# Optimization experiments

Hardware: AMD Instinct MI355X
Metric: run time of the kernel (lower is better)

## Reference

```python
"""One inference step (DEPTH layers) of a hybrid decoder with parallel head groups.

Each layer:
  h = RMSNorm(x)
  [q | f | i | g | u] = h @ w_in                         (one combined input projection)
  head group A (HGRN2, 4 heads, key dim 128, value dim 128):
      f_t = lb + (1-lb)*sigmoid(f), S_t = diag(f_t) S_{t-1} + (1-f_t) outer i_t,
      o_t = S_t^T silu(q_t); per-head RMSNorm; output gate sigmoid(g)
  head group B (multi-scale causal pooling, 4 channel groups, windows 2/4/8/16):
      trailing mean over the window (cumulative-sum form) minus the token,
      per-group linear map, per-channel scale
  x = x + concat(A, B) @ w_out                            (one output projection)
  x = x + CrossAttn(RMSNorm(x), memory K/V)               (4 heads over 256 memory tokens)
  x = x + SwiGLU(RMSNorm(x))
final RMSNorm.

Inputs:
  x_prompt    (BATCH, SEQ, D_MODEL)          positions 0..SEQ-1
  x_sample    (DEC_BATCH, DEC_SEQ, D_MODEL)  positions PAST_LEN..PAST_LEN+DEC_SEQ-1
  mem_prompt  (BATCH, 256, D_MODEL)
  state_hgrn  (DEPTH, DEC_BATCH, 4, 128, 128)   HGRN2 recurrent matrix state
  state_pool  (DEPTH, DEC_BATCH, 15, 512)       last 15 pooling-input rows
  cache_mem_k (DEPTH, DEC_BATCH, 256, 4, 256)   memory keys
  cache_mem_v (DEPTH, DEC_BATCH, 256, 4, 256)   memory values
  weights (leading DEPTH axis; hgrn_lb is a shared (DEPTH+1, 512) table)

Returns the tuple
  (y_prompt        (BATCH, SEQ, D_MODEL),
   y_sample        (DEC_BATCH, DEC_SEQ, D_MODEL),
   new_hgrn_prompt (DEPTH, BATCH, 4, 128, 128),
   new_pool_prompt (DEPTH, BATCH, 15, 512),
   new_mem_k_prompt(DEPTH, BATCH, 256, 4, 256),
   new_mem_v_prompt(DEPTH, BATCH, 256, 4, 256),
   new_hgrn_sample (DEPTH, DEC_BATCH, 4, 128, 128),
   new_pool_sample (DEPTH, DEC_BATCH, 15, 512))
"""
import jax, jax.numpy as jnp
from jax import lax

D_MODEL = 1024
BATCH = 8
SEQ = 2048
DEPTH = 1
DEC_BATCH = 128
DEC_SEQ = 1
PAST_LEN = 16384

MIX_WIDTH = D_MODEL
HGRN_WIDTH = MIX_WIDTH // 2
HGRN_HEADS = 4
HGRN_DK = HGRN_WIDTH // HGRN_HEADS
HGRN_DV = HGRN_WIDTH // HGRN_HEADS
HGRN_CHUNK = 64
POOL_WIDTH = MIX_WIDTH - HGRN_WIDTH
POOL_WINDOWS = (2, 4, 8, 16)
POOL_GROUPS = len(POOL_WINDOWS)
POOL_GROUP_DIM = POOL_WIDTH // POOL_GROUPS
POOL_STATE = max(POOL_WINDOWS) - 1
IN_PROJ = 4 * HGRN_WIDTH + POOL_WIDTH
MEM_LEN = 256
X_HEADS = 4
X_HEAD_DIM = D_MODEL // X_HEADS
D_FF = -(-8 * D_MODEL // (3 * 256)) * 256
EPS = 1e-6


def rmsnorm(x, g):
    xf = x.astype(jnp.float32)
    y = xf * lax.rsqrt(jnp.mean(xf * xf, axis=-1, keepdims=True) + EPS)
    return (y * g.astype(jnp.float32)).astype(x.dtype)


def hgrn2_chunked(q, k, v, logf, s0):
    """q, k, logf: (B, L, H, DK); v: (B, L, H, DV); s0: (B, H, DK, DV) float32.
    Per-token inclusive recurrence evaluated block-wise over chunks of C positions."""
    B, L, H, DK = q.shape
    DV = v.shape[-1]
    C = HGRN_CHUNK if L % HGRN_CHUNK == 0 else L
    n = L // C

    def chunks(a):
        return a.reshape(B, n, C, H, a.shape[-1]).transpose(1, 0, 3, 2, 4)

    causal = jnp.tril(jnp.ones((C, C), dtype=bool))
    mid = (C - 1) // 2

    def step(S, inp):
        qc, kc, vc, lc = inp
        b = jnp.cumsum(lc, axis=2)
        m = b[:, :, mid:mid + 1, :]
        inter = jnp.einsum('bhck,bhkv->bhcv', qc * jnp.exp(b), S)
        a = jnp.einsum('bhck,bhsk->bhcs', qc * jnp.exp(b - m), kc * jnp.exp(m - b))
        intra = jnp.einsum('bhcs,bhsv->bhcv', jnp.where(causal, a, 0.0), vc)
        b_end = b[:, :, -1:, :]
        S = jnp.exp(b_end[:, :, 0, :])[..., None] * S + jnp.einsum(
            'bhck,bhcv->bhkv', kc * jnp.exp(b_end - b), vc)
        return S, inter + intra

    S, o = lax.scan(step, s0, (chunks(q), chunks(k), chunks(v), chunks(logf)))
    return o.transpose(1, 0, 3, 2, 4).reshape(B, L, H, DV), S


def multiscale_pool(u, past, start_pos):
    """u: (B, L, POOL_WIDTH) new rows; past: (B, POOL_STATE, POOL_WIDTH) preceding rows
    (zeros before position 0). Trailing-window mean per channel group minus the token."""
    B, L, _ = u.shape
    P = POOL_STATE
    ext = jnp.concatenate([past.astype(jnp.float32), u.astype(jnp.float32)], axis=1)
    cs = jnp.concatenate([jnp.zeros((B, 1, POOL_WIDTH), jnp.float32),
                          jnp.cumsum(ext, axis=1)], axis=1)
    pos = start_pos + jnp.arange(L)
    outs = []
    for g, w in enumerate(POOL_WINDOWS):
        sl = slice(g * POOL_GROUP_DIM, (g + 1) * POOL_GROUP_DIM)
        hi = cs[:, P + 1:P + 1 + L, sl]
        lo = cs[:, P + 1 - w:P + 1 - w + L, sl]
        cnt = jnp.minimum(pos + 1, w).astype(jnp.float32)[None, :, None]
        outs.append((hi - lo) / cnt)
    return jnp.concatenate(outs, axis=-1) - u.astype(jnp.float32)


def mem_kv(mem, g, w_kv):
    B, M, _ = mem.shape
    kv = rmsnorm(mem, g) @ w_kv
    k, v = jnp.split(kv, 2, axis=-1)
    return (k.reshape(B, M, X_HEADS, X_HEAD_DIM), v.reshape(B, M, X_HEADS, X_HEAD_DIM))


def cross_attend(h, mk, mv, w_q, w_o):
    B, L, _ = h.shape
    q = (h @ w_q).reshape(B, L, X_HEADS, X_HEAD_DIM)
    s = jnp.einsum('blhd,bmhd->bhlm', q.astype(jnp.float32), mk.astype(jnp.float32)) * (X_HEAD_DIM ** -0.5)
    p = jax.nn.softmax(s, axis=-1)
    o = jnp.einsum('bhlm,bmhd->blhd', p, mv.astype(jnp.float32))
    return o.reshape(B, L, D_MODEL).astype(h.dtype) @ w_o


def run_trunk(x, s_hgrn, s_pool, mem_k, mem_v, start_pos, lb_all, g_mix, w_in, hgrn_norm,
              pool_mix, pool_scale, w_out, g_cross, w_cq, w_co, g_ffn, w_ffn_in, w_ffn_out, g_final):
    B, L, _ = x.shape
    new_h, new_p = [], []
    for l in range(DEPTH):
        h = rmsnorm(x, g_mix[l])
        proj = h @ w_in[l]
        qr, fr, ir, gr, u = jnp.split(
            proj, [HGRN_WIDTH, 2 * HGRN_WIDTH, 3 * HGRN_WIDTH, 4 * HGRN_WIDTH], axis=-1)
        lb = lb_all[l]
        zf = fr.astype(jnp.float32)
        logf = jnp.log(lb + (1.0 - lb) * jax.nn.sigmoid(zf))
        kk = (1.0 - lb) * jax.nn.sigmoid(-zf)
        qq = jax.nn.silu(qr.astype(jnp.float32))
        shp = (B, L, HGRN_HEADS, HGRN_DK)
        o, S = hgrn2_chunked(qq.reshape(shp), kk.reshape(shp),
                             ir.astype(jnp.float32).reshape(B, L, HGRN_HEADS, HGRN_DV),
                             logf.reshape(shp), s_hgrn[l].astype(jnp.float32))
        o = o * lax.rsqrt(jnp.mean(o * o, axis=-1, keepdims=True) + EPS)
        o = o * hgrn_norm[l].astype(jnp.float32).reshape(HGRN_HEADS, HGRN_DV)
        y_a = o.reshape(B, L, HGRN_WIDTH) * jax.nn.sigmoid(gr.astype(jnp.float32))
        new_h.append(S.astype(x.dtype))
        past = s_pool[l].astype(u.dtype)
        pooled = multiscale_pool(u, past, start_pos)
        y_b = jnp.einsum('blgc,gcd->blgd',
                         pooled.reshape(B, L, POOL_GROUPS, POOL_GROUP_DIM),
                         pool_mix[l].astype(jnp.float32)).reshape(B, L, POOL_WIDTH)
        y_b = y_b * pool_scale[l].astype(jnp.float32)
        new_p.append(jnp.concatenate([past, u], axis=1)[:, -POOL_STATE:].astype(x.dtype))
        x = x + jnp.concatenate([y_a, y_b], axis=-1).astype(x.dtype) @ w_out[l]
        x = x + cross_attend(rmsnorm(x, g_cross[l]), mem_k[l], mem_v[l], w_cq[l], w_co[l])
        a, bgate = jnp.split(rmsnorm(x, g_ffn[l]) @ w_ffn_in[l], 2, axis=-1)
        x = x + (jax.nn.silu(a) * bgate) @ w_ffn_out[l]
    return rmsnorm(x, g_final), jnp.stack(new_h), jnp.stack(new_p)


def setup_inputs(seed: int = 0) -> dict:
    key = jax.random.key(seed)
    ks = jax.random.split(key, 24)
    f32 = jnp.float32
    nrm = lambda k, s, sc: jax.random.normal(k, s, f32) * sc
    gain = lambda k, s: 1.0 + 0.02 * jax.random.normal(k, s, f32)
    return {
        "x_prompt": nrm(ks[0], (BATCH, SEQ, D_MODEL), 1.0),
        "x_sample": nrm(ks[1], (DEC_BATCH, DEC_SEQ, D_MODEL), 1.0),
        "mem_prompt": nrm(ks[2], (BATCH, MEM_LEN, D_MODEL), 1.0),
        "state_hgrn": nrm(ks[3], (DEPTH, DEC_BATCH, HGRN_HEADS, HGRN_DK, HGRN_DV), 0.3),
        "state_pool": nrm(ks[4], (DEPTH, DEC_BATCH, POOL_STATE, POOL_WIDTH), 1.0),
        "cache_mem_k": nrm(ks[5], (DEPTH, DEC_BATCH, MEM_LEN, X_HEADS, X_HEAD_DIM), 1.0),
        "cache_mem_v": nrm(ks[6], (DEPTH, DEC_BATCH, MEM_LEN, X_HEADS, X_HEAD_DIM), 1.0),
        "g_mix": gain(ks[7], (DEPTH, D_MODEL)),
        "w_in": nrm(ks[8], (DEPTH, D_MODEL, IN_PROJ), D_MODEL ** -0.5),
        "hgrn_lb": nrm(ks[9], (DEPTH + 1, HGRN_WIDTH), 0.1),
        "hgrn_norm": gain(ks[10], (DEPTH, HGRN_WIDTH)),
        "pool_mix": nrm(ks[11], (DEPTH, POOL_GROUPS, POOL_GROUP_DIM, POOL_GROUP_DIM), POOL_GROUP_DIM ** -0.5),
        "pool_scale": gain(ks[12], (DEPTH, POOL_WIDTH)),
        "w_out": nrm(ks[13], (DEPTH, MIX_WIDTH, D_MODEL), MIX_WIDTH ** -0.5),
        "g_mem": gain(ks[14], (DEPTH, D_MODEL)),
        "w_mem_kv": nrm(ks[15], (DEPTH, D_MODEL, 2 * D_MODEL), D_MODEL ** -0.5),
        "g_cross": gain(ks[16], (DEPTH, D_MODEL)),
        "w_cq": nrm(ks[17], (DEPTH, D_MODEL, D_MODEL), D_MODEL ** -0.5),
        "w_co": nrm(ks[18], (DEPTH, D_MODEL, D_MODEL), D_MODEL ** -0.5),
        "g_ffn": gain(ks[19], (DEPTH, D_MODEL)),
        "w_ffn_in": nrm(ks[20], (DEPTH, D_MODEL, 2 * D_FF), D_MODEL ** -0.5),
        "w_ffn_out": nrm(ks[21], (DEPTH, D_FF, D_MODEL), D_FF ** -0.5),
        "g_final": gain(ks[22], (D_MODEL,)),
    }


def reference(x_prompt, x_sample, mem_prompt, state_hgrn, state_pool, cache_mem_k, cache_mem_v,
              g_mix, w_in, hgrn_lb, hgrn_norm, pool_mix, pool_scale, w_out, g_mem, w_mem_kv,
              g_cross, w_cq, w_co, g_ffn, w_ffn_in, w_ffn_out, g_final):
    lb_all = jnp.cumsum(jax.nn.softmax(hgrn_lb.astype(jnp.float32), axis=0), axis=0)
    kv = [mem_kv(mem_prompt, g_mem[l], w_mem_kv[l]) for l in range(DEPTH)]
    new_mem_k = jnp.stack([p[0] for p in kv])
    new_mem_v = jnp.stack([p[1] for p in kv])
    s0_hgrn = jnp.zeros((DEPTH, BATCH, HGRN_HEADS, HGRN_DK, HGRN_DV), x_prompt.dtype)
    s0_pool = jnp.zeros((DEPTH, BATCH, POOL_STATE, POOL_WIDTH), x_prompt.dtype)
    y_prompt, hgrn_p, pool_p = run_trunk(
        x_prompt, s0_hgrn, s0_pool, new_mem_k, new_mem_v, 0, lb_all, g_mix, w_in, hgrn_norm,
        pool_mix, pool_scale, w_out, g_cross, w_cq, w_co, g_ffn, w_ffn_in, w_ffn_out, g_final)
    y_sample, hgrn_s, pool_s = run_trunk(
        x_sample, state_hgrn, state_pool, cache_mem_k, cache_mem_v, PAST_LEN, lb_all, g_mix, w_in,
        hgrn_norm, pool_mix, pool_scale, w_out, g_cross, w_cq, w_co, g_ffn, w_ffn_in, w_ffn_out, g_final)
    return (y_prompt, y_sample, hgrn_p, pool_p, new_mem_k, new_mem_v, hgrn_s, pool_s)
```

## Files before the change

kernel.hip:

```cpp
#include <hip/hip_runtime.h>
#include <hip/hip_cooperative_groups.h>
#include <cstdio>
#include <cstdint>
namespace cg = cooperative_groups;
namespace pg8 {
#define PG8_LAS __attribute__((address_space(3)))
typedef unsigned short bf16_t;
typedef short bf16x8 __attribute__((ext_vector_type(8)));
typedef float f32x4 __attribute__((ext_vector_type(4)));
typedef unsigned u32x4 __attribute__((ext_vector_type(4)));
constexpr int BM = 256, BK = 64, HALF = 128, HTB = HALF * BK * 2  , STAGE_BYTES = 8 * HTB, NXCD = 8, WGM = 8;

__host__ __device__ __forceinline__ int lds_byte(int r, int c) { const int st = (r >> 4) * 2 + (c >> 5), rr = r & 15, cc = c & 31, ob = rr * 64 + cc * 2; return st * 1024 + (ob ^ (((ob >> 9) & 1) << 5)); }
__host__ __device__ __forceinline__ void stage_rc(int b, int& R, int& C) { const int st = b / 1024, sb = b % 1024, swz = sb ^ (((sb >> 9) & 1) << 5); R = (st >> 1) * 16 + swz / 64; C = (st & 1) * 32 + (swz % 64) / 2; }
__host__ __device__ __forceinline__ int perm32(int rho) { const int n = rho >> 4, i = rho & 15; return 8 * (i >> 2) + 4 * n + (i & 3); }

struct Unit { int pm, pn; };
struct Gemm { const bf16_t* A; const bf16_t* Bt; int M, N, K; };

struct StaticOrder {
    int nM, nN, nwg, G, c;
    __host__ __device__ void init(int M, int N, int G_, int c_) { nM = M / BM; nN = N / BM; nwg = nM * nN; G = G_; c = c_; }
    __host__ __device__ bool next(int i, Unit& u) const {
        const long L = (long)i * G + c; if (L >= nwg) return false;
        int wgid = (int)L; { const int q = nwg / NXCD, r = nwg % NXCD, xcd = wgid % NXCD, off = wgid / NXCD; wgid = (xcd < r ? xcd * (q + 1) : r * (q + 1) + (xcd - r) * q) + off; }
        const int nig = WGM * nN, gid = wgid / nig, fm = gid * WGM, gsz = (nM - fm) < WGM ? (nM - fm) : WGM;
        u.pm = fm + ((wgid % nig) % gsz); u.pn = (wgid % nig) / gsz; return true;
    }
    __device__ __forceinline__ void a_ready(const Unit&) const {}
    __device__ __forceinline__ void done(const Unit&) const {}
};

__device__ __forceinline__ unsigned cvt_pk_bf16(float lo, float hi) { unsigned r; asm volatile("v_cvt_pk_bf16_f32 %0, %1, %2" : "=v"(r) : "v"(lo), "v"(hi)); return r; }
typedef unsigned u32x2 __attribute__((ext_vector_type(2)));
__device__ __forceinline__ float sigm(float z) { return 1.0f / (1.0f + __expf(-z)); }
constexpr float RMS_EPS = 1e-6f;

struct EpiInProj {
    static constexpr bool PERM = true, AFTER_DRAIN = false;
    bf16_t *QQ, *KK, *VV, *GG; float *LF, *UU; const float* lbraw;
    __device__ __forceinline__ void operator()(const f32x4 (&acc)[2][2][4][2], const Unit& u, int wr, int wc, int fr, int fq) const {
        const int seg = u.pn >> 1, colt = (u.pn & 1) * 256;
        const int row0 = u.pm * BM + wr * 64 + fr;
#pragma unroll
        for (int bj = 0; bj < 2; ++bj) {
            const int cs = colt + bj * HALF + wc * 32 + 8 * fq;
            float lb[8];
            if (seg == 1) {
#pragma unroll
                for (int j = 0; j < 8; ++j) { const float l0 = lbraw[cs + j], l1 = lbraw[512 + cs + j]; lb[j] = 1.0f / (1.0f + __expf(l1 - l0)); }
            } else {
#pragma unroll
                for (int j = 0; j < 8; ++j) lb[j] = 0.f;
            }
#pragma unroll
            for (int ai = 0; ai < 2; ++ai)
#pragma unroll
                for (int m = 0; m < 4; ++m) {
                    const size_t off = (size_t)(row0 + ai * HALF + m * 16) * 512 + cs;
                    const f32x4 v0 = acc[ai][bj][m][0], v1 = acc[ai][bj][m][1];
                    float z[8] = {v0[0], v0[1], v0[2], v0[3], v1[0], v1[1], v1[2], v1[3]};
                    if (seg == 0) {
#pragma unroll
                        for (int j = 0; j < 8; ++j) z[j] = z[j] * sigm(z[j]);
                        u32x4 w; w.x = cvt_pk_bf16(z[0], z[1]); w.y = cvt_pk_bf16(z[2], z[3]); w.z = cvt_pk_bf16(z[4], z[5]); w.w = cvt_pk_bf16(z[6], z[7]);
                        *(u32x4*)(QQ + off) = w;
                    } else if (seg == 1) {
                        float lf[8], kk[8];
#pragma unroll
                        for (int j = 0; j < 8; ++j) { const float e = __expf(-z[j]); const float sg = 1.0f / (1.0f + e); const float sgn = e / (1.0f + e);
                            lf[j] = __logf(lb[j] + (1.0f - lb[j]) * sg); kk[j] = (1.0f - lb[j]) * sgn; }
                        *(f32x4*)(LF + off) = (f32x4){lf[0], lf[1], lf[2], lf[3]}; *(f32x4*)(LF + off + 4) = (f32x4){lf[4], lf[5], lf[6], lf[7]};
                        u32x4 w; w.x = cvt_pk_bf16(kk[0], kk[1]); w.y = cvt_pk_bf16(kk[2], kk[3]); w.z = cvt_pk_bf16(kk[4], kk[5]); w.w = cvt_pk_bf16(kk[6], kk[7]);
                        *(u32x4*)(KK + off) = w;
                    } else if (seg == 2) {
                        u32x4 w; w.x = cvt_pk_bf16(z[0], z[1]); w.y = cvt_pk_bf16(z[2], z[3]); w.z = cvt_pk_bf16(z[4], z[5]); w.w = cvt_pk_bf16(z[6], z[7]);
                        *(u32x4*)(VV + off) = w;
                    } else if (seg == 3) {
#pragma unroll
                        for (int j = 0; j < 8; ++j) z[j] = sigm(z[j]);
                        u32x4 w; w.x = cvt_pk_bf16(z[0], z[1]); w.y = cvt_pk_bf16(z[2], z[3]); w.z = cvt_pk_bf16(z[4], z[5]); w.w = cvt_pk_bf16(z[6], z[7]);
                        *(u32x4*)(GG + off) = w;
                    } else {
                        *(f32x4*)(UU + off) = v0; *(f32x4*)(UU + off + 4) = v1;
                    }
                }
        }
    }
};

struct EpiMemKV {
    static constexpr bool PERM = true, AFTER_DRAIN = false;
    float *outK, *outV; bf16_t* KB;
    __device__ __forceinline__ void operator()(const f32x4 (&acc)[2][2][4][2], const Unit& u, int wr, int wc, int fr, int fq) const {
        const bool isk = u.pn < 4; float* o = isk ? outK : outV; const int colt = (u.pn & 3) * 256;
        const int row0 = u.pm * BM + wr * 64 + fr;
#pragma unroll
        for (int ai = 0; ai < 2; ++ai)
#pragma unroll
            for (int m = 0; m < 4; ++m)
#pragma unroll
                for (int bj = 0; bj < 2; ++bj) {
                    const size_t off = (size_t)(row0 + ai * HALF + m * 16) * 1024 + colt + bj * HALF + wc * 32 + 8 * fq;
                    const f32x4 v0 = acc[ai][bj][m][0], v1 = acc[ai][bj][m][1];
                    *(f32x4*)(o + off) = v0; *(f32x4*)(o + off + 4) = v1;
                    if (isk) { u32x4 w; w.x = cvt_pk_bf16(v0[0], v0[1]); w.y = cvt_pk_bf16(v0[2], v0[3]); w.z = cvt_pk_bf16(v1[0], v1[1]); w.w = cvt_pk_bf16(v1[2], v1[3]); *(u32x4*)(KB + off) = w; }
                }
    }
};

struct EpiBf16Scale {
    static constexpr bool PERM = true, AFTER_DRAIN = false;
    bf16_t* O; int ldc; const float* ss; float scale;
    __device__ __forceinline__ void operator()(const f32x4 (&acc)[2][2][4][2], const Unit& u, int wr, int wc, int fr, int fq) const {
        const int row0 = u.pm * BM + wr * 64 + fr;
#pragma unroll
        for (int ai = 0; ai < 2; ++ai)
#pragma unroll
            for (int m = 0; m < 4; ++m) {
                const int row = row0 + ai * HALF + m * 16;
                const float sc = ss ? scale * __builtin_amdgcn_rsqf(ss[row] * (1.0f / 1024.0f) + RMS_EPS) : scale;
#pragma unroll
                for (int bj = 0; bj < 2; ++bj) {
                    const size_t off = (size_t)row * ldc + u.pn * BM + bj * HALF + wc * 32 + 8 * fq;
                    const f32x4 v0 = acc[ai][bj][m][0] * sc, v1 = acc[ai][bj][m][1] * sc;
                    u32x4 w; w.x = cvt_pk_bf16(v0[0], v0[1]); w.y = cvt_pk_bf16(v0[2], v0[3]); w.z = cvt_pk_bf16(v1[0], v1[1]); w.w = cvt_pk_bf16(v1[2], v1[3]);
                    *(u32x4*)(O + off) = w;
                }
            }
    }
};

struct EpiResid {
    static constexpr bool PERM = true, AFTER_DRAIN = false;
    const float* baseP; const float* baseS; int base_rows;
    float* out; int out_rows;
    bf16_t* outb; float* ss;
    __device__ __forceinline__ void operator()(const f32x4 (&acc)[2][2][4][2], const Unit& u, int wr, int wc, int fr, int fq) const {
        const int row0 = u.pm * BM + wr * 64 + fr;
#pragma unroll
        for (int ai = 0; ai < 2; ++ai)
#pragma unroll
            for (int m = 0; m < 4; ++m) {
                const int row = row0 + ai * HALF + m * 16;
                const float* bp = row < 16384 ? baseP + (size_t)row * 1024 : baseS + (size_t)(row - 16384) * 1024;
                const bool bok = row < base_rows, ook = row < out_rows;
                float s = 0.f;
#pragma unroll
                for (int bj = 0; bj < 2; ++bj) {
                    const int col = u.pn * BM + bj * HALF + wc * 32 + 8 * fq;
                    f32x4 b0 = (f32x4){0.f, 0.f, 0.f, 0.f}, b1 = b0;
                    if (bok) { b0 = *(const f32x4*)(bp + col); b1 = *(const f32x4*)(bp + col + 4); }
                    const f32x4 v0 = acc[ai][bj][m][0] + b0, v1 = acc[ai][bj][m][1] + b1;
                    s += (v0[0] * v0[0] + v0[1] * v0[1]) + (v0[2] * v0[2] + v0[3] * v0[3]) + (v1[0] * v1[0] + v1[1] * v1[1]) + (v1[2] * v1[2] + v1[3] * v1[3]);
                    if (ook) { *(f32x4*)(out + (size_t)row * 1024 + col) = v0; *(f32x4*)(out + (size_t)row * 1024 + col + 4) = v1; }
                    if (outb) { u32x4 w; w.x = cvt_pk_bf16(v0[0], v0[1]); w.y = cvt_pk_bf16(v0[2], v0[3]); w.z = cvt_pk_bf16(v1[0], v1[1]); w.w = cvt_pk_bf16(v1[2], v1[3]); *(u32x4*)(outb + (size_t)row * 1024 + col) = w; }
                }
                s += __shfl_xor(s, 16); s += __shfl_xor(s, 32);
                if (fq == 0) atomicAdd(ss + row, s);
            }
    }
};

struct EpiSwiGLU {
    static constexpr bool PERM = true, AFTER_DRAIN = false;
    bf16_t* ACT; const float* ss;
    __device__ __forceinline__ void operator()(const f32x4 (&acc)[2][2][4][2], const Unit& u, int wr, int wc, int fr, int fq) const {
        const int row0 = u.pm * BM + wr * 64 + fr;
#pragma unroll
        for (int ai = 0; ai < 2; ++ai)
#pragma unroll
            for (int m = 0; m < 4; ++m) {
                const int row = row0 + ai * HALF + m * 16;
                const float r = __builtin_amdgcn_rsqf(ss[row] * (1.0f / 1024.0f) + RMS_EPS);
#pragma unroll
                for (int bj = 0; bj < 2; ++bj) {
                    const int J = u.pn * 128 + bj * 64 + wc * 16 + 4 * fq;
                    const f32x4 a = acc[ai][bj][m][0] * r, b = acc[ai][bj][m][1] * r;
                    float o[4];
#pragma unroll
                    for (int j = 0; j < 4; ++j) o[j] = a[j] * sigm(a[j]) * b[j];
                    u32x2 w; w.x = cvt_pk_bf16(o[0], o[1]); w.y = cvt_pk_bf16(o[2], o[3]);
                    *(u32x2*)(ACT + (size_t)row * 2816 + J) = w;
                }
            }
    }
};

template <class Epi, class Sched, bool ALIGN_EPI = false, bool SP2 = false>
__device__ __forceinline__ void gemm_phase(PG8_LAS unsigned char* lds, const Gemm g, const Sched& S, const Epi& E) {
    const int tid = threadIdx.x, wid = __builtin_amdgcn_readfirstlane(tid >> 6), lane = tid & 63, wr = wid >> 2, wc = wid & 3, fr = lane & 15, fq = lane >> 4;
    const int K = g.K, nt = K / BK;
    unsigned voffA[2], voffB[2];
#pragma unroll
    for (int i = 0; i < 2; ++i) { int R, C; stage_rc(tid * 16 + i * 8192, R, C); const int Rb = Epi::PERM ? ((R & ~31) + perm32(R & 31)) : R;
        voffA[i] = (unsigned)(R * K + C) * 2u; voffB[i] = (unsigned)(Rb * K + C) * 2u; }
    const size_t kstep = (size_t)(BK * 2);
    const size_t hstep = (size_t)HALF * K * 2;
    const size_t tstep = 2 * hstep;
    const unsigned ldsw = (unsigned)wid * 1024u;
    const int aoff = lds_byte(wr * 64 + fr, fq * 8), boff = lds_byte(wc * 32 + fr, fq * 8);
#define PG8_SA(b, h) (((b) * 2 + (h)) * HTB)
#define PG8_SB(b, h) ((4 + (b) * 2 + (h)) * HTB)
#define PG8_STAGE(bufoff, gbase, voff) do { _Pragma("unroll") for (int _i = 0; _i < 2; ++_i) \
        __builtin_amdgcn_global_load_lds((const unsigned*)((const char*)(gbase) + (voff)[_i]), (PG8_LAS unsigned*)(lds + (bufoff) + ldsw + _i * 8192), 16, 0, 0); } while (0)
#define PG8_LDA(dst, b, h) do { _Pragma("unroll") for (int m = 0; m < 4; ++m) _Pragma("unroll") for (int k = 0; k < 2; ++k) dst[m][k] = *(const PG8_LAS bf16x8*)(lds + PG8_SA(b, h) + aoff + m * 2048 + k * 1024); } while (0)
#define PG8_LDB(dst, b, h) do { _Pragma("unroll") for (int n = 0; n < 2; ++n) _Pragma("unroll") for (int k = 0; k < 2; ++k) dst[n][k] = *(const PG8_LAS bf16x8*)(lds + PG8_SB(b, h) + boff + n * 2048 + k * 1024); } while (0)
#define PG8_MMA(ai, bj, At, Bt) do { __builtin_amdgcn_s_setprio(1); _Pragma("unroll") for (int m = 0; m < 4; ++m) _Pragma("unroll") for (int n = 0; n < 2; ++n) _Pragma("unroll") for (int k = 0; k < 2; ++k) \
        acc[ai][bj][m][n] = __builtin_amdgcn_mfma_f32_16x16x32_bf16(Bt[n][k], At[m][k], acc[ai][bj][m][n], 0, 0, 0); __builtin_amdgcn_s_setprio(0); } while (0)
#define PG8_WAIT_V(n) asm volatile("s_waitcnt vmcnt(" #n ")" ::: "memory")
#define PG8_WAIT_L(n) asm volatile("s_waitcnt lgkmcnt(" #n ")" ::: "memory")
#define PG8_BAR __builtin_amdgcn_s_barrier()
#define PG8_SCHED __builtin_amdgcn_sched_barrier(0)
    Unit cur, nxt; int ui = 0;
    if (!S.next(0, cur)) return;
    f32x4 acc[2][2][4][2];
#pragma unroll
    for (int a = 0; a < 2; ++a)
#pragma unroll
        for (int b = 0; b < 2; ++b)
#pragma unroll
            for (int m = 0; m < 4; ++m)
#pragma unroll
                for (int n = 0; n < 2; ++n) acc[a][b][m][n] = (f32x4){0.f, 0.f, 0.f, 0.f};
    bf16x8 At[4][2], B0[2][2], B1[2][2];
    const char* cA = (const char*)g.A + (size_t)cur.pm * tstep; const char* cB = (const char*)g.Bt + (size_t)cur.pn * tstep;
    S.a_ready(cur);
    if constexpr (SP2) {
        PG8_STAGE(PG8_SB(0, 0), cB, voffB); PG8_STAGE(PG8_SB(0, 1), cB + hstep, voffB); PG8_STAGE(PG8_SA(0, 0), cA, voffA); PG8_STAGE(PG8_SA(0, 1), cA + hstep, voffA);
        if (wr == 1) PG8_BAR;
        PG8_WAIT_V(2); PG8_BAR;
        PG8_STAGE(PG8_SB(1, 0), cB + kstep, voffB); PG8_STAGE(PG8_SA(1, 0), cA + kstep, voffA); PG8_STAGE(PG8_SB(1, 1), cB + hstep + kstep, voffB);
        PG8_WAIT_V(6); PG8_BAR;
    } else {
        PG8_STAGE(PG8_SB(0, 0), cB, voffB); PG8_STAGE(PG8_SA(0, 0), cA, voffA); PG8_STAGE(PG8_SB(0, 1), cB + hstep, voffB); PG8_STAGE(PG8_SA(0, 1), cA + hstep, voffA);
        if (wr == 1) PG8_BAR;
        PG8_WAIT_V(4); PG8_BAR;
        PG8_STAGE(PG8_SB(1, 0), cB + kstep, voffB); PG8_STAGE(PG8_SA(1, 0), cA + kstep, voffA); PG8_STAGE(PG8_SB(1, 1), cB + hstep + kstep, voffB);
        PG8_WAIT_V(6); PG8_BAR;
    }
    for (;;) {
        const bool has_next = S.next(ui + 1, nxt);
        const char* nA = has_next ? (const char*)g.A + (size_t)nxt.pm * tstep : cA; const char* nB = has_next ? (const char*)g.Bt + (size_t)nxt.pn * tstep : cB;
        for (int t = 0; t < nt; t += 2) {
            const bool last = (t == nt - 2);
            const char* a1 = cA + (size_t)(t + 1) * kstep;
            const char* a2 = last ? nA : cA + (size_t)(t + 2) * kstep; const char* b2 = last ? nB : cB + (size_t)(t + 2) * kstep;
            const char* a3 = a2 + kstep; const char* b3 = b2 + kstep;
            if (last && has_next) S.a_ready(nxt);
            if constexpr (SP2) {
            PG8_LDB(B0, 0, 0); PG8_LDB(B1, 0, 1); PG8_SCHED; PG8_LDA(At, 0, 0); PG8_STAGE(PG8_SA(1, 1), a1 + hstep, voffA);
            PG8_WAIT_V(8); PG8_WAIT_L(0); PG8_BAR; PG8_MMA(0, 0, At, B0); PG8_MMA(0, 1, At, B1); PG8_BAR; PG8_SCHED;
            PG8_LDA(At, 0, 1); PG8_STAGE(PG8_SB(0, 0), b2, voffB); PG8_STAGE(PG8_SB(0, 1), b2 + hstep, voffB); PG8_STAGE(PG8_SA(0, 0), a2, voffA);
            PG8_WAIT_V(8); PG8_WAIT_L(0); PG8_BAR; PG8_MMA(1, 0, At, B0); PG8_MMA(1, 1, At, B1); PG8_BAR; PG8_SCHED;
            PG8_LDB(B0, 1, 0); PG8_LDB(B1, 1, 1); PG8_SCHED; PG8_LDA(At, 1, 0); PG8_STAGE(PG8_SA(0, 1), a2 + hstep, voffA);
            PG8_WAIT_V(8); PG8_WAIT_L(0); PG8_BAR; PG8_MMA(0, 0, At, B0); PG8_MMA(0, 1, At, B1); PG8_BAR; PG8_SCHED;
            PG8_LDA(At, 1, 1); PG8_STAGE(PG8_SB(1, 0), b3, voffB); PG8_STAGE(PG8_SB(1, 1), b3 + hstep, voffB); PG8_STAGE(PG8_SA(1, 0), a3, voffA);
            PG8_WAIT_V(8); PG8_WAIT_L(0); PG8_BAR; PG8_MMA(1, 0, At, B0); PG8_MMA(1, 1, At, B1); PG8_BAR; PG8_SCHED;
            } else {
            PG8_LDB(B0, 0, 0); PG8_SCHED; PG8_LDA(At, 0, 0); PG8_STAGE(PG8_SA(1, 1), a1 + hstep, voffA);
            PG8_WAIT_L(8); PG8_BAR; PG8_WAIT_L(0); PG8_MMA(0, 0, At, B0); PG8_BAR; PG8_SCHED;
            PG8_LDB(B1, 0, 1); PG8_STAGE(PG8_SB(0, 0), b2, voffB);
            PG8_BAR; PG8_WAIT_L(0); PG8_MMA(0, 1, At, B1); PG8_BAR;
            PG8_LDA(At, 0, 1); PG8_STAGE(PG8_SA(0, 0), a2, voffA);
            PG8_BAR; PG8_WAIT_L(0); PG8_MMA(1, 0, At, B0); PG8_BAR; PG8_SCHED;
            PG8_STAGE(PG8_SB(0, 1), b2 + hstep, voffB);
            PG8_WAIT_V(6); PG8_BAR; PG8_MMA(1, 1, At, B1); PG8_BAR;
            PG8_LDB(B0, 1, 0); PG8_SCHED; PG8_LDA(At, 1, 0); PG8_STAGE(PG8_SA(0, 1), a2 + hstep, voffA);
            PG8_WAIT_L(8); PG8_BAR; PG8_WAIT_L(0); PG8_MMA(0, 0, At, B0); PG8_BAR; PG8_SCHED;
            PG8_LDB(B1, 1, 1); PG8_STAGE(PG8_SB(1, 0), b3, voffB);
            PG8_BAR; PG8_WAIT_L(0); PG8_MMA(0, 1, At, B1); PG8_BAR;
            PG8_LDA(At, 1, 1); PG8_STAGE(PG8_SA(1, 0), a3, voffA);
            PG8_BAR; PG8_WAIT_L(0); PG8_MMA(1, 0, At, B0); PG8_BAR; PG8_SCHED;
            PG8_STAGE(PG8_SB(1, 1), b3 + hstep, voffB);
            PG8_WAIT_V(6); PG8_BAR; PG8_MMA(1, 1, At, B1); PG8_BAR;
            }
        }
        if constexpr (ALIGN_EPI) { if (wr == 0) PG8_BAR; }
        if constexpr (!Epi::AFTER_DRAIN) { E(acc, cur, wr, wc, fr, fq); S.done(cur); }
        if (!has_next) break;
#pragma unroll
        for (int a = 0; a < 2; ++a)
#pragma unroll
            for (int b = 0; b < 2; ++b)
#pragma unroll
                for (int m = 0; m < 4; ++m)
#pragma unroll
                    for (int n = 0; n < 2; ++n) acc[a][b][m][n] = (f32x4){0.f, 0.f, 0.f, 0.f};
        cur = nxt; cA = nA; cB = nB; ++ui;
        if constexpr (ALIGN_EPI) { if (wr == 1) PG8_BAR; }
    }
    PG8_WAIT_V(0);
    if constexpr (!ALIGN_EPI) { if (wr == 0) PG8_BAR; }
    PG8_BAR;
    if constexpr (Epi::AFTER_DRAIN) { E.fused(acc, cur, wr, wc, fr, fq, lds, wid, lane); S.done(cur); }
#undef PG8_SA
#undef PG8_SB
#undef PG8_STAGE
#undef PG8_LDA
#undef PG8_LDB
#undef PG8_MMA
#undef PG8_WAIT_V
#undef PG8_WAIT_L
#undef PG8_BAR
#undef PG8_SCHED
}
}
#define LAS __attribute__((address_space(3)))
#define XB_TMO      128
#define XB_XCNT(j)  (256  + 64 * (j))
#define XB_XSUB(j)  (1280 + 64 * (j))
#define XB_XGEN(j)  (2304 + 64 * (j))
#define XB_TOP      3328
#define XB_TOPGEN   3392
#define XCD_BAR_WORDS 3456
#define XB_SPIN_CAP (1u << 18)

__device__ __forceinline__ unsigned xb_ld(unsigned* p)              { return __hip_atomic_load(p, __ATOMIC_RELAXED, __HIP_MEMORY_SCOPE_AGENT); }
__device__ __forceinline__ unsigned xb_add(unsigned* p, unsigned v) { return __hip_atomic_fetch_add(p, v, __ATOMIC_RELAXED, __HIP_MEMORY_SCOPE_AGENT); }
__device__ __forceinline__ unsigned xb_xcc_id() { return (unsigned)__builtin_amdgcn_s_getreg((3 << 11) | 20) & 0xFu; }
#define XB_SPIN(cond, bar) do { unsigned _sp = 0; while (cond) { __builtin_amdgcn_s_sleep(1); \
    if ((++_sp & 255u) == 0u) { if (xb_ld(&(bar)[XB_TMO])) break; if (_sp > XB_SPIN_CAP) { atomicAdd(&(bar)[XB_TMO], 1u); break; } } } } while (0)

struct XcdBarrier {
    unsigned* bar; unsigned x;
    volatile LAS unsigned* st;
};

__device__ __forceinline__ XcdBarrier xcd_barrier_post(unsigned* bar, volatile LAS unsigned* st) {
    XcdBarrier b; b.bar = bar; b.x = xb_xcc_id(); b.st = st;
    if (threadIdx.x == 0) (void)xb_add(&bar[XB_XCNT(b.x)], 1u);
    return b;
}
__device__ __forceinline__ void xcd_barrier_complete(unsigned* bar, unsigned x, unsigned& nloc, unsigned& nx) {
    const unsigned G = gridDim.x * gridDim.y * gridDim.z;
    unsigned sum, cnt, mine, sp = 0u;
    for (;;) {
        sum = 0u; cnt = 0u; mine = 0u;
#pragma unroll
        for (unsigned j = 0; j < 16; ++j) { const unsigned c = xb_ld(&bar[XB_XCNT(j)]); sum += c; cnt += (c > 0u) ? 1u : 0u; mine = (j == x) ? c : mine; }
        if (sum == G) break;
        __builtin_amdgcn_s_sleep(1);
        if ((++sp & 255u) == 0u) { if (xb_ld(&bar[XB_TMO])) break; if (sp > XB_SPIN_CAP) { atomicAdd(&bar[XB_TMO], 1u); break; } }
    }
    nloc = mine > 0u ? mine : 1u; nx = cnt > 0u ? cnt : 1u;
}

__device__ __forceinline__ void xcd_barrier(const XcdBarrier& b) {
    asm volatile("s_waitcnt vmcnt(0)" ::: "memory");
    __syncthreads();
    if (threadIdx.x == 0) {
        unsigned* bar = b.bar;
        __builtin_amdgcn_s_waitcnt(0);
        unsigned nloc = b.st[0], nx = b.st[1];
        if (nloc == 0u) { xcd_barrier_complete(bar, b.x, nloc, nx); b.st[0] = nloc; b.st[1] = nx; }
        const unsigned old = xb_add(&bar[XB_XSUB(b.x)], 1u);
        const unsigned gen = old / nloc;
        if (old + 1u == (gen + 1u) * nloc) {
            __builtin_amdgcn_fence(__ATOMIC_RELEASE, "agent");
            asm volatile("s_waitcnt vmcnt(0)" ::: "memory");
            const unsigned og = xb_add(&bar[XB_TOP], 1u);
            const unsigned tg = og / nx;
            if (og + 1u == (tg + 1u) * nx) xb_add(&bar[XB_TOPGEN], 1u);
            else XB_SPIN(xb_ld(&bar[XB_TOPGEN]) == tg, bar);
            __builtin_amdgcn_fence(__ATOMIC_ACQUIRE, "agent");
            xb_add(&bar[XB_XGEN(b.x)], 1u);
            asm volatile("s_waitcnt vmcnt(0)" ::: "memory");
        } else {
            XB_SPIN(xb_ld(&bar[XB_XGEN(b.x)]) == gen, bar);
            __builtin_amdgcn_fence(__ATOMIC_ACQUIRE, "agent");
            asm volatile("s_waitcnt vmcnt(0)" ::: "memory");
        }
    }
    __syncthreads();
}

using pg8::bf16_t; using pg8::f32x4; using pg8::u32x4; using pg8::bf16x8;
typedef unsigned u32x2v __attribute__((ext_vector_type(2)));
constexpr int DM = 1024, NPR = 16384, NSM = 128, MT = 16640, NVALID = 16512, SEQ = 2048;
constexpr int HW = 512, NIN = 2560, DFF = 2816, NFF2 = 5632, MEMR = 2048;
constexpr float EPS = 1e-6f;
constexpr int NTHREADS = 512;
constexpr int LDS_BYTES = 147456;

constexpr size_t O_YP = 0, O_YS = 16777216, O_HP = 16908288, O_PP = 17432576, O_MK = 17494016, O_MV = 19591168, O_HS = 21688320, O_PS = 30076928;

constexpr size_t MiB = 1u << 20;
constexpr size_t WS_SS1 = 0, WS_SS2 = 128 * 1024, WS_SS3 = 256 * 1024, WS_BAR = 512 * 1024, BAR_BYTES = 16384;
constexpr size_t WS_WIN = 1 * MiB, WS_WOUT = 6 * MiB, WS_WCQ = 8 * MiB, WS_WCO = 10 * MiB, WS_WFFI = 12 * MiB, WS_WFFO = 23 * MiB, WS_WKV = 29 * MiB, WS_PMIX = 33 * MiB;
constexpr size_t WS_MEMH = 34 * MiB, WS_KB = 38 * MiB, WS_VT = 42 * MiB, WS_DEC = 46 * MiB;
constexpr size_t WS_H0 = 47 * MiB;
constexpr size_t WS_MIX = 80 * MiB;
constexpr size_t WS_X1 = 113 * MiB;
constexpr size_t WS_Q = 178 * MiB;
constexpr size_t WS_O = 211 * MiB;
constexpr size_t WS_SL = 244 * MiB;
constexpr size_t WS_A = 309 * MiB;
constexpr size_t WS_QQ = WS_A, WS_KK = WS_A + 17 * MiB, WS_VV = WS_A + 34 * MiB, WS_GG = WS_A + 51 * MiB, WS_LF = WS_A + 68 * MiB, WS_UU = WS_A + 101 * MiB;
constexpr size_t WS_END = 443 * MiB;

struct Args { const float* in[23]; float* out; unsigned char* ws; int ph_lo, ph_hi; };

__device__ __forceinline__ unsigned f2bf(float f) { unsigned u = __builtin_bit_cast(unsigned, f); return (u + 0x7fffu + ((u >> 16) & 1u)) >> 16; }
__device__ __forceinline__ unsigned pk2(float lo, float hi) { return f2bf(lo) | (f2bf(hi) << 16); }
__device__ __forceinline__ float bf2f(unsigned h) { return __uint_as_float(h << 16); }
__device__ __forceinline__ float bfe(const u32x4& v, int j) { const unsigned w = v[j >> 1]; return (j & 1) ? __uint_as_float(w & 0xffff0000u) : __uint_as_float(w << 16); }
__device__ __forceinline__ unsigned short bfr(const u32x4& v, int j) { const unsigned w = v[j >> 1]; return (unsigned short)((j & 1) ? (w >> 16) : (w & 0xffffu)); }
__device__ __forceinline__ float wave_sum(float v) {
#pragma unroll
    for (int o = 1; o < 64; o <<= 1) v += __shfl_xor(v, o);
    return v;
}
#define MFMA16(a, b, c) __builtin_amdgcn_mfma_f32_16x16x32_bf16((a), (b), (c), 0, 0, 0)

template <int MODE>
__device__ __forceinline__ void tr_item(const float* W, int K, int N, bf16_t* WT, const float* gk, float* scr, int item, int lane) {
    const int nblk = N / 32, kb = item / nblk, nb = item % nblk, k0 = 64 * kb, n0 = 32 * nb;
#pragma unroll 8
    for (int i = 0; i < 32; ++i) { const int kk = 2 * i + (lane >> 5); scr[kk * 33 + (lane & 31)] = W[(size_t)(k0 + kk) * N + n0 + (lane & 31)]; }
    asm volatile("s_waitcnt lgkmcnt(0)" ::: "memory");
    const int c = lane & 7;
    float g8[8];
#pragma unroll
    for (int i = 0; i < 8; ++i) g8[i] = gk ? gk[k0 + 8 * c + i] : 1.0f;
#pragma unroll
    for (int j = 0; j < 4; ++j) { const int n = (lane >> 3) + 8 * j; const float* s = scr + (8 * c) * 33 + n;
        u32x4 o; o.x = pk2(s[0 * 33] * g8[0], s[1 * 33] * g8[1]); o.y = pk2(s[2 * 33] * g8[2], s[3 * 33] * g8[3]); o.z = pk2(s[4 * 33] * g8[4], s[5 * 33] * g8[5]); o.w = pk2(s[6 * 33] * g8[6], s[7 * 33] * g8[7]);
        int row = n0 + n;
        if (MODE == 1) { const int half = row >= DFF ? 1 : 0; const int J = row - half * DFF;
            row = 256 * (J >> 7) + 128 * ((J >> 6) & 1) + 32 * ((J >> 4) & 3) + 8 * ((J >> 2) & 3) + 4 * half + (J & 3); }
        *(u32x4*)(WT + (size_t)row * K + k0 + 8 * c) = o; }
    asm volatile("s_waitcnt lgkmcnt(0)" ::: "memory");
}
__device__ __forceinline__ void rms_row_to_bf16(const float* xrow, const float* g, bf16_t* orow, int lane) {
    const f32x4* xr = (const f32x4*)xrow + lane; const f32x4* gr = (const f32x4*)g + lane;
    f32x4 v[4]; float s = 0.f;
#pragma unroll
    for (int j = 0; j < 4; ++j) { v[j] = xr[64 * j]; s += (v[j].x * v[j].x + v[j].y * v[j].y) + (v[j].z * v[j].z + v[j].w * v[j].w); }
    const float rstd = 1.0f / sqrtf(wave_sum(s) * (1.f / DM) + EPS);
    unsigned long long* o8 = (unsigned long long*)orow + lane;
#pragma unroll
    for (int j = 0; j < 4; ++j) { const f32x4 gg = gr[64 * j];
        o8[64 * j] = (unsigned long long)pk2(v[j].x * rstd * gg.x, v[j].y * rstd * gg.y) | ((unsigned long long)pk2(v[j].z * rstd * gg.z, v[j].w * rstd * gg.w) << 32); }
}
__device__ __forceinline__ void p0_prologue(const Args& A, unsigned char* lds, int G) {
    const int tid = threadIdx.x, lane = tid & 63, wave = tid >> 6;
    float* scr = (float*)(lds + wave * 16384);
    unsigned char* ws = A.ws;
    const int gw = blockIdx.x * 8 + wave, NGW = G * 8;
    constexpr int I_IN = 16 * 80, I_OUT = 16 * 32, I_CQ = 16 * 32, I_CO = 16 * 32, I_FFI = 16 * 176, I_FFO = 44 * 32, I_KV = 16 * 64, I_PM = 4 * 8;
    constexpr int NITEMS = I_IN + I_OUT + I_CQ + I_CO + I_FFI + I_FFO + I_KV + I_PM;
    for (int it = gw; it < NITEMS; it += NGW) {
        int r = it;
        if (r < I_IN) { tr_item<0>(A.in[8], DM, NIN, (bf16_t*)(ws + WS_WIN), nullptr, scr, r, lane); continue; } r -= I_IN;
        if (r < I_OUT) { tr_item<0>(A.in[13], DM, DM, (bf16_t*)(ws + WS_WOUT), nullptr, scr, r, lane); continue; } r -= I_OUT;
        if (r < I_CQ) { tr_item<0>(A.in[17], DM, DM, (bf16_t*)(ws + WS_WCQ), A.in[16], scr, r, lane); continue; } r -= I_CQ;
        if (r < I_CO) { tr_item<0>(A.in[18], DM, DM, (bf16_t*)(ws + WS_WCO), nullptr, scr, r, lane); continue; } r -= I_CO;
        if (r < I_FFI) { tr_item<1>(A.in[20], DM, NFF2, (bf16_t*)(ws + WS_WFFI), A.in[19], scr, r, lane); continue; } r -= I_FFI;
        if (r < I_FFO) { tr_item<0>(A.in[21], DFF, DM, (bf16_t*)(ws + WS_WFFO), nullptr, scr, r, lane); continue; } r -= I_FFO;
        if (r < I_KV) { tr_item<0>(A.in[15], DM, 2 * DM, (bf16_t*)(ws + WS_WKV), nullptr, scr, r, lane); continue; } r -= I_KV;
        { const int g = r >> 3; tr_item<0>(A.in[11] + (size_t)g * 128 * 128, 128, 128, (bf16_t*)(ws + WS_PMIX) + (size_t)g * 128 * 128, nullptr, scr, r & 7, lane); }
    }
    bf16_t* H0 = (bf16_t*)(ws + WS_H0);
    for (int m = gw; m < NVALID; m += NGW) { const float* xr = m < NPR ? A.in[0] + (size_t)m * DM : A.in[1] + (size_t)(m - NPR) * DM; rms_row_to_bf16(xr, A.in[7], H0 + (size_t)m * DM, lane); }
    bf16_t* MEMH = (bf16_t*)(ws + WS_MEMH);
    for (int m = gw; m < MEMR; m += NGW) rms_row_to_bf16(A.in[2] + (size_t)m * DM, A.in[14], MEMH + (size_t)m * DM, lane);
    const int gt = blockIdx.x * NTHREADS + tid, NGT = G * NTHREADS;
    for (int i = gt; i < (MT - NVALID) * DM / 8; i += NGT) { const u32x4 z = {0u, 0u, 0u, 0u};
        ((u32x4*)(ws + WS_H0) + (size_t)NVALID * DM / 8)[i] = z; ((u32x4*)(ws + WS_MIX) + (size_t)NVALID * DM / 8)[i] = z; ((u32x4*)(ws + WS_O) + (size_t)NVALID * DM / 8)[i] = z; }
    for (int i = gt; i < MT; i += NGT) { ((float*)(ws + WS_SS1))[i] = 0.f; ((float*)(ws + WS_SS2))[i] = 0.f; ((float*)(ws + WS_SS3))[i] = 0.f; }
}

constexpr int L_BC = 0, L_TOT = 32768, L_QM = 34816, L_KM = 52224, L_VT = 69632, L_SP = 88064, L_AL = 122880, L_PART = 132096;
__device__ __forceinline__ void hgrn_cumsum(const float* LF, int R0, int C0, float* Bc, float* tot, int t) {
#pragma unroll
    for (int i = 0; i < 4; ++i) { const int idx = i * 512 + t, s = idx >> 5, k4 = idx & 31; *(f32x4*)(Bc + s * 128 + k4 * 4) = *(const f32x4*)(LF + (size_t)(R0 + s) * HW + C0 + k4 * 4); }
    __syncthreads();
    const int seg = t >> 7, k = t & 127; float run = 0.f;
#pragma unroll
    for (int i = 0; i < 16; ++i) { run += Bc[(seg * 16 + i) * 128 + k]; Bc[(seg * 16 + i) * 128 + k] = run; }
    tot[seg * 128 + k] = run;
    __syncthreads();
    float off = 0.f;
#pragma unroll
    for (int j = 0; j < 3; ++j) off += (j < seg) ? tot[j * 128 + k] : 0.f;
#pragma unroll
    for (int i = 0; i < 16; ++i) Bc[(seg * 16 + i) * 128 + k] += off;
    __syncthreads();
}
__device__ __forceinline__ void hgrn_local_unit(const Args& A, unsigned char* lds, int unit) {
    const int t = threadIdx.x, w = t >> 6, l = t & 63, lr = l & 15, lq = l >> 4;
    const int bh = unit >> 5, c = unit & 31, b = bh >> 2, h = bh & 3, R0 = b * SEQ + c * 64, C0 = h * 128;
    unsigned char* ws = A.ws;
    float* Bc = (float*)(lds + L_BC); float* tot = (float*)(lds + L_TOT);
    bf16_t* kdT = (bf16_t*)(lds + L_QM); bf16_t* vT = (bf16_t*)(lds + L_VT);
    hgrn_cumsum((const float*)(ws + WS_LF), R0, C0, Bc, tot, t);
    const bf16_t* KK = (const bf16_t*)(ws + WS_KK); const bf16_t* VV = (const bf16_t*)(ws + WS_VV);
#pragma unroll
    for (int i = 0; i < 2; ++i) { const int idx = (i * 512 + t) * 8, s = idx >> 7, k0 = idx & 127;
        const u32x4 kk = *(const u32x4*)(KK + (size_t)(R0 + s) * HW + C0 + k0), vv = *(const u32x4*)(VV + (size_t)(R0 + s) * HW + C0 + k0);
#pragma unroll
        for (int j = 0; j < 8; ++j) { const float e = __expf(Bc[63 * 128 + k0 + j] - Bc[s * 128 + k0 + j]);
            kdT[(k0 + j) * 72 + s] = (bf16_t)f2bf(bfe(kk, j) * e); vT[(k0 + j) * 72 + s] = bfr(vv, j); } }
    __syncthreads();
    f32x4 acc[8];
#pragma unroll
    for (int i = 0; i < 8; ++i) acc[i] = (f32x4){0.f, 0.f, 0.f, 0.f};
#pragma unroll
    for (int ks = 0; ks < 2; ++ks) { const bf16x8 a = *(const bf16x8*)(kdT + (16 * w + lr) * 72 + ks * 32 + lq * 8);
#pragma unroll
        for (int vt = 0; vt < 8; ++vt) { const bf16x8 bb = *(const bf16x8*)(vT + (16 * vt + lr) * 72 + ks * 32 + lq * 8); acc[vt] = MFMA16(a, bb, acc[vt]); } }
    float* SL = (float*)(ws + WS_SL) + (size_t)unit * 16384;
#pragma unroll
    for (int vt = 0; vt < 8; ++vt)
#pragma unroll
        for (int r = 0; r < 4; ++r) SL[(16 * w + lq * 4 + r) * 128 + 16 * vt + lr] = acc[vt][r];
    if (t < 128) ((float*)(ws + WS_DEC))[unit * 128 + t] = __expf(Bc[63 * 128 + t]);
    __syncthreads();
}
__device__ __forceinline__ void hgrn_out_unit(const Args& A, unsigned char* lds, int unit) {
    const int t = threadIdx.x, w = t >> 6, l = t & 63, lr = l & 15, lq = l >> 4;
    const int bh = unit >> 5, c = unit & 31, b = bh >> 2, h = bh & 3, R0 = b * SEQ + c * 64, C0 = h * 128;
    unsigned char* ws = A.ws;
    float* Bc = (float*)(lds + L_BC); float* tot = (float*)(lds + L_TOT); float* part = (float*)(lds + L_PART);
    bf16_t* qm = (bf16_t*)(lds + L_QM); bf16_t* km = (bf16_t*)(lds + L_KM); bf16_t* vT = (bf16_t*)(lds + L_VT); bf16_t* spT = (bf16_t*)(lds + L_SP); bf16_t* aL = (bf16_t*)(lds + L_AL);
    hgrn_cumsum((const float*)(ws + WS_LF), R0, C0, Bc, tot, t);
    const bf16_t* QQ = (const bf16_t*)(ws + WS_QQ); const bf16_t* KK = (const bf16_t*)(ws + WS_KK); const bf16_t* VV = (const bf16_t*)(ws + WS_VV);
#pragma unroll
    for (int i = 0; i < 2; ++i) { const int idx = (i * 512 + t) * 8, s = idx >> 7, k0 = idx & 127;
        const size_t go = (size_t)(R0 + s) * HW + C0 + k0;
        const u32x4 qq = *(const u32x4*)(QQ + go), kk = *(const u32x4*)(KK + go), vv = *(const u32x4*)(VV + go);
        float qv[8], kv[8];
#pragma unroll
        for (int j = 0; j < 8; ++j) { const float d = Bc[s * 128 + k0 + j] - Bc[31 * 128 + k0 + j];
            qv[j] = bfe(qq, j) * __expf(d); kv[j] = bfe(kk, j) * __expf(-d); vT[(k0 + j) * 72 + s] = bfr(vv, j); }
        u32x4 o; o.x = pk2(qv[0], qv[1]); o.y = pk2(qv[2], qv[3]); o.z = pk2(qv[4], qv[5]); o.w = pk2(qv[6], qv[7]); *(u32x4*)(qm + s * 136 + k0) = o;
        o.x = pk2(kv[0], kv[1]); o.y = pk2(kv[2], kv[3]); o.z = pk2(kv[4], kv[5]); o.w = pk2(kv[6], kv[7]); *(u32x4*)(km + s * 136 + k0) = o; }
    const float* SL = (const float*)(ws + WS_SL) + (size_t)unit * 16384;
#pragma unroll
    for (int i = 0; i < 8; ++i) { const int idx = i * 512 + t, k = idx >> 5, v4 = idx & 31; const f32x4 sv = *(const f32x4*)(SL + k * 128 + v4 * 4); const float em = __expf(Bc[31 * 128 + k]);
#pragma unroll
        for (int j = 0; j < 4; ++j) spT[(v4 * 4 + j) * 136 + k] = (bf16_t)f2bf(sv[j] * em); }
    __syncthreads();
    {
        const int ct = w & 3;
        f32x4 a2[2]; a2[0] = (f32x4){0.f, 0.f, 0.f, 0.f}; a2[1] = a2[0];
#pragma unroll
        for (int ks = 0; ks < 4; ++ks) { const bf16x8 a = *(const bf16x8*)(qm + (16 * ct + lr) * 136 + ks * 32 + lq * 8);
#pragma unroll
            for (int i = 0; i < 2; ++i) { const int st = (w >> 2) * 2 + i; const bf16x8 bb = *(const bf16x8*)(km + (16 * st + lr) * 136 + ks * 32 + lq * 8); a2[i] = MFMA16(a, bb, a2[i]); } }
#pragma unroll
        for (int i = 0; i < 2; ++i) { const int st = (w >> 2) * 2 + i, s = 16 * st + lr;
#pragma unroll
            for (int r = 0; r < 4; ++r) { const int cc = 16 * ct + lq * 4 + r; aL[cc * 72 + s] = (bf16_t)f2bf(s <= cc ? a2[i][r] : 0.f); } }
    }
    __syncthreads();
    const int ct = w & 3, vh = w >> 2;
    f32x4 o4[4];
#pragma unroll
    for (int i = 0; i < 4; ++i) o4[i] = (f32x4){0.f, 0.f, 0.f, 0.f};
#pragma unroll
    for (int ks = 0; ks < 4; ++ks) { const bf16x8 a = *(const bf16x8*)(qm + (16 * ct + lr) * 136 + ks * 32 + lq * 8);
#pragma unroll
        for (int i = 0; i < 4; ++i) { const int vt = vh * 4 + i; const bf16x8 bb = *(const bf16x8*)(spT + (16 * vt + lr) * 136 + ks * 32 + lq * 8); o4[i] = MFMA16(a, bb, o4[i]); } }
#pragma unroll
    for (int ks = 0; ks < 2; ++ks) { const bf16x8 a = *(const bf16x8*)(aL + (16 * ct + lr) * 72 + ks * 32 + lq * 8);
#pragma unroll
        for (int i = 0; i < 4; ++i) { const int vt = vh * 4 + i; const bf16x8 bb = *(const bf16x8*)(vT + (16 * vt + lr) * 72 + ks * 32 + lq * 8); o4[i] = MFMA16(a, bb, o4[i]); } }
#pragma unroll
    for (int r = 0; r < 4; ++r) { float s = 0.f;
#pragma unroll
        for (int i = 0; i < 4; ++i) s += o4[i][r] * o4[i][r];
        s += __shfl_xor(s, 1); s += __shfl_xor(s, 2); s += __shfl_xor(s, 4); s += __shfl_xor(s, 8);
        if (lr == 0) part[vh * 64 + 16 * ct + lq * 4 + r] = s; }
    __syncthreads();
    const float* hn = A.in[10]; const bf16_t* GG = (const bf16_t*)(ws + WS_GG); bf16_t* MIX = (bf16_t*)(ws + WS_MIX);
#pragma unroll
    for (int r = 0; r < 4; ++r) { const int cc = 16 * ct + lq * 4 + r; const float rstd = __builtin_amdgcn_rsqf((part[cc] + part[64 + cc]) * (1.0f / 128.0f) + EPS);
#pragma unroll
        for (int i = 0; i < 4; ++i) { const int v = (vh * 4 + i) * 16 + lr; const float g = bf2f(GG[(size_t)(R0 + cc) * HW + C0 + v]);
            MIX[(size_t)(R0 + cc) * DM + C0 + v] = (bf16_t)f2bf(o4[i][r] * rstd * hn[C0 + v] * g); } }
    __syncthreads();
}
__device__ __forceinline__ void hgrn_scan(const Args& A, int G) {
    float* SLb = (float*)(A.ws + WS_SL); const float* DEC = (const float*)(A.ws + WS_DEC); float* outp = A.out + O_HP;
    for (int e = blockIdx.x * NTHREADS + threadIdx.x; e < 32 * 4096; e += G * NTHREADS) { const int bh = e >> 12, i4 = e & 4095, k = i4 >> 5;
        f32x4 S = (f32x4){0.f, 0.f, 0.f, 0.f};
        f32x4* p = (f32x4*)(SLb + (size_t)bh * 32 * 16384) + i4;
        f32x4 cur = p[0];
#pragma unroll 4
        for (int c = 0; c < 32; ++c) { const f32x4 nxt = (c < 31) ? p[(size_t)(c + 1) * 4096] : cur; const float d = DEC[(bh * 32 + c) * 128 + k];
            p[(size_t)c * 4096] = S; S = S * d + cur; cur = nxt; }
        *((f32x4*)(outp + (size_t)bh * 16384) + i4) = S; }
}
__device__ __forceinline__ void pool_states(const Args& A, int G) {
    const float* UU = (const float*)(A.ws + WS_UU);
    const int gt = blockIdx.x * NTHREADS + threadIdx.x, NGT = G * NTHREADS;
    for (int i = gt; i < 8 * 15 * 512; i += NGT) { const int cch = i & 511, j = (i >> 9) % 15, b = i / (15 * 512); A.out[O_PP + i] = UU[(size_t)(b * SEQ + 2033 + j) * HW + cch]; }
    for (int i = gt; i < 128 * 15 * 512; i += NGT) { const int cch = i & 511, j = (i >> 9) % 15, b = i / (15 * 512);
        A.out[O_PS + i] = (j < 14) ? A.in[4][(size_t)(b * 15 + j + 1) * 512 + cch] : UU[(size_t)(NPR + b) * HW + cch]; }
}
__device__ __forceinline__ void hgrn_sample_unit(const Args& A, unsigned char* lds, int unit) {
    const int t = threadIdx.x, b = unit >> 2, h = unit & 3, row = NPR + b, C0 = h * 128;
    unsigned char* ws = A.ws;
    float* qs = (float*)lds; float* ks = qs + 128; float* fs = ks + 128; float* vs = fs + 128; float* po = vs + 128;
    float* red = po + 16 * 128;
    if (t < 128) { const size_t go = (size_t)row * HW + C0 + t;
        qs[t] = bf2f(((const bf16_t*)(ws + WS_QQ))[go]); ks[t] = bf2f(((const bf16_t*)(ws + WS_KK))[go]); fs[t] = __expf(((const float*)(ws + WS_LF))[go]); vs[t] = bf2f(((const bf16_t*)(ws + WS_VV))[go]); }
    __syncthreads();
    const int v4 = t & 31, kg = t >> 5;
    const float* S0 = A.in[3] + (size_t)unit * 16384; float* S1 = A.out + O_HS + (size_t)unit * 16384;
    const f32x4 vv = *(const f32x4*)(vs + v4 * 4);
    f32x4 o = (f32x4){0.f, 0.f, 0.f, 0.f};
#pragma unroll
    for (int i = 0; i < 8; ++i) { const int k = kg * 8 + i; const f32x4 s = *(const f32x4*)(S0 + k * 128 + v4 * 4); const f32x4 sn = s * fs[k] + vv * ks[k]; *(f32x4*)(S1 + k * 128 + v4 * 4) = sn; o += sn * qs[k]; }
    *(f32x4*)(po + kg * 128 + v4 * 4) = o;
    __syncthreads();
    float ov = 0.f;
    if (t < 128) {
#pragma unroll
        for (int i = 0; i < 16; ++i) ov += po[i * 128 + t];
        const float sq = wave_sum(ov * ov); if ((t & 63) == 0) red[t >> 6] = sq; }
    __syncthreads();
    if (t < 128) { const float rstd = __builtin_amdgcn_rsqf((red[0] + red[1]) * (1.0f / 128.0f) + EPS); const float g = bf2f(((const bf16_t*)(ws + WS_GG))[(size_t)row * HW + C0 + t]);
        ((bf16_t*)(ws + WS_MIX))[(size_t)row * DM + C0 + t] = (bf16_t)f2bf(ov * rstd * A.in[10][C0 + t] * g); }
    __syncthreads();
}

constexpr int LP_EXT = 0, LP_PL = 40448, LP_MX = 57856;
__device__ __forceinline__ void pool_unit(const Args& A, unsigned char* lds, int unit) {
    const int t = threadIdx.x, w = t >> 6, l = t & 63, lr = l & 15, lq = l >> 4;
    const int tt = unit >> 2, g = unit & 3, win = 2 << g;
    unsigned char* ws = A.ws;
    float* ext = (float*)(lds + LP_EXT); bf16_t* pl = (bf16_t*)(lds + LP_PL); bf16_t* mx = (bf16_t*)(lds + LP_MX);
    const float* UU = (const float*)(ws + WS_UU);
    {
        const bf16_t* PM = (const bf16_t*)(ws + WS_PMIX) + (size_t)g * 16384;
#pragma unroll
        for (int i = 0; i < 4; ++i) { const int idx = i * 512 + t, d = idx >> 4, c8 = idx & 15; *(u32x4*)(mx + d * 136 + c8 * 8) = *(const u32x4*)(PM + d * 128 + c8 * 8); }
    }
    int rowbase;
    if (tt < 256) {
        const int b = tt >> 5, t0 = (tt & 31) * 64; rowbase = b * SEQ + t0;
        for (int idx = t; idx < 79 * 32; idx += NTHREADS) { const int i = idx >> 5, c4 = idx & 31; const int tp = t0 - 15 + i;
            f32x4 v = (f32x4){0.f, 0.f, 0.f, 0.f}; if (tp >= 0) v = *(const f32x4*)(UU + (size_t)(b * SEQ + tp) * HW + g * 128 + c4 * 4);
            *(f32x4*)(ext + i * 128 + c4 * 4) = v; }
        __syncthreads();
        const int cch = t & 127, tg = t >> 7;
#pragma unroll 4
        for (int i = 0; i < 16; ++i) { const int tok = tg * 16 + i; float s = 0.f;
            for (int j = 0; j < win; ++j) s += ext[(15 + tok - j) * 128 + cch];
            const int cnt = min(t0 + tok + 1, win);
            pl[tok * 136 + cch] = (bf16_t)f2bf(s / (float)cnt - ext[(15 + tok) * 128 + cch]); }
    } else {
        const int sb0 = (tt - 256) * 64; rowbase = NPR + sb0;
        const int cch = t & 127, tg = t >> 7;
        for (int i = 0; i < 16; ++i) { const int tok = tg * 16 + i, sb = sb0 + tok; const float uv = UU[(size_t)(NPR + sb) * HW + g * 128 + cch]; float s = uv;
            for (int j = 16 - win; j < 15; ++j) s += A.in[4][(size_t)(sb * 15 + j) * 512 + g * 128 + cch];
            pl[tok * 136 + cch] = (bf16_t)f2bf(s / (float)win - uv); }
    }
    __syncthreads();
    const int ct = w & 3, dh = w >> 2;
    f32x4 o4[4];
#pragma unroll
    for (int i = 0; i < 4; ++i) o4[i] = (f32x4){0.f, 0.f, 0.f, 0.f};
#pragma unroll
    for (int ks = 0; ks < 4; ++ks) { const bf16x8 a = *(const bf16x8*)(pl + (16 * ct + lr) * 136 + ks * 32 + lq * 8);
#pragma unroll
        for (int i = 0; i < 4; ++i) { const int dt = dh * 4 + i; const bf16x8 bb = *(const bf16x8*)(mx + (16 * dt + lr) * 136 + ks * 32 + lq * 8); o4[i] = MFMA16(a, bb, o4[i]); } }
    bf16_t* MIX = (bf16_t*)(ws + WS_MIX); const float* psc = A.in[12];
#pragma unroll
    for (int i = 0; i < 4; ++i) { const int d = (dh * 4 + i) * 16 + lr; const float sc = psc[g * 128 + d];
#pragma unroll
        for (int r = 0; r < 4; ++r) { const int tok = 16 * ct + lq * 4 + r; MIX[(size_t)(rowbase + tok) * DM + 512 + g * 128 + d] = (bf16_t)f2bf(o4[i][r] * sc); } }
    __syncthreads();
}

__device__ __forceinline__ void attn_prompt_unit(const Args& A, unsigned char* lds, int unit) {
    const int t = threadIdx.x, w = t >> 6, l = t & 63, lr = l & 15, lq = l >> 4;
    const int qt = unit & 15, h = (unit >> 4) & 3, b = unit >> 6;
    unsigned char* ws = A.ws;
    const bf16_t* Q = (const bf16_t*)(ws + WS_Q); const bf16_t* KB = (const bf16_t*)(ws + WS_KB); const bf16_t* VT = (const bf16_t*)(ws + WS_VT); bf16_t* O = (bf16_t*)(ws + WS_O);
    const int R0 = b * SEQ + qt * 128 + 16 * w;
    bf16_t* CB = (bf16_t*)lds;
    bf16_t* Pw = (bf16_t*)(lds + 73728) + w * (16 * 264);
    const bf16_t* kg = KB + (size_t)(b * 256) * DM + h * 256;
    const bf16_t* vg = VT + (size_t)(h * 256) * MEMR + b * 256;
    u32x4 stg[4];
#define AT_LOADK(c) _Pragma("unroll") for (int i_ = 0; i_ < 4; ++i_) { const int idx_ = i_ * 512 + t; stg[i_] = *(const u32x4*)(kg + (size_t)((c) * 64 + (idx_ >> 5)) * DM + (idx_ & 31) * 8); }
#define AT_LOADV(c) _Pragma("unroll") for (int i_ = 0; i_ < 4; ++i_) { const int idx_ = i_ * 512 + t; stg[i_] = *(const u32x4*)(vg + (size_t)(idx_ >> 3) * MEMR + (c) * 64 + (idx_ & 7) * 8); }
#define AT_STOREK(bf) _Pragma("unroll") for (int i_ = 0; i_ < 4; ++i_) { const int idx_ = i_ * 512 + t; *(u32x4*)(CB + (bf) * 18432 + (idx_ >> 5) * 264 + (idx_ & 31) * 8) = stg[i_]; }
#define AT_STOREV(bf) _Pragma("unroll") for (int i_ = 0; i_ < 4; ++i_) { const int idx_ = i_ * 512 + t; *(u32x4*)(CB + (bf) * 18432 + (idx_ >> 3) * 72 + (idx_ & 7) * 8) = stg[i_]; }
    AT_LOADK(0);
    bf16x8 qa[8];
#pragma unroll
    for (int ks = 0; ks < 8; ++ks) qa[ks] = *(const bf16x8*)(Q + (size_t)(R0 + lr) * DM + h * 256 + ks * 32 + lq * 8);
    AT_STOREK(0);
    __syncthreads();
    f32x4 sacc[16]; f32x4 oacc[16]; bf16x8 pa[8]; float rinv[4];
#pragma unroll
    for (int st = 0; st < 8; ++st) {
        if (st + 1 < 4) { AT_LOADK(st + 1); } else if (st + 1 < 8) { AT_LOADV(st - 3); }
        const bf16_t* cb = CB + (st & 1) * 18432;
        if (st < 4) {
#pragma unroll
            for (int nt = 0; nt < 4; ++nt) { f32x4 acc = (f32x4){0.f, 0.f, 0.f, 0.f};
#pragma unroll
                for (int ks = 0; ks < 8; ++ks) { const bf16x8 bb = *(const bf16x8*)(cb + (nt * 16 + lr) * 264 + ks * 32 + lq * 8); acc = MFMA16(qa[ks], bb, acc); }
                sacc[st * 4 + nt] = acc; __builtin_amdgcn_sched_barrier(0); }
        } else {
            if (st == 4) {
#pragma unroll
                for (int r = 0; r < 4; ++r) { float mx = sacc[0][r];
#pragma unroll
                    for (int nt = 1; nt < 16; ++nt) mx = fmaxf(mx, sacc[nt][r]);
                    mx = fmaxf(mx, __shfl_xor(mx, 1)); mx = fmaxf(mx, __shfl_xor(mx, 2)); mx = fmaxf(mx, __shfl_xor(mx, 4)); mx = fmaxf(mx, __shfl_xor(mx, 8));
                    float sum = 0.f;
#pragma unroll
                    for (int nt = 0; nt < 16; ++nt) { const float p = __builtin_amdgcn_exp2f(sacc[nt][r] - mx); sum += p; Pw[(lq * 4 + r) * 264 + nt * 16 + lr] = (bf16_t)f2bf(p); }
                    sum += __shfl_xor(sum, 1); sum += __shfl_xor(sum, 2); sum += __shfl_xor(sum, 4); sum += __shfl_xor(sum, 8);
                    rinv[r] = 1.0f / sum; }
                asm volatile("s_waitcnt lgkmcnt(0)" ::: "memory");
#pragma unroll
                for (int ks = 0; ks < 8; ++ks) pa[ks] = *(const bf16x8*)(Pw + lr * 264 + ks * 32 + lq * 8);
#pragma unroll
                for (int dt = 0; dt < 16; ++dt) oacc[dt] = (f32x4){0.f, 0.f, 0.f, 0.f};
            }
            const int c = st - 4;
#pragma unroll
            for (int dt = 0; dt < 16; ++dt)
#pragma unroll
                for (int k2 = 0; k2 < 2; ++k2) { const bf16x8 bb = *(const bf16x8*)(cb + (dt * 16 + lr) * 72 + k2 * 32 + lq * 8); oacc[dt] = MFMA16(pa[c * 2 + k2], bb, oacc[dt]); if (k2 == 1 && (dt & 1)) __builtin_amdgcn_sched_barrier(0); }
        }
        if (st + 1 < 4) { AT_STOREK((st + 1) & 1); } else if (st + 1 < 8) { AT_STOREV((st + 1) & 1); }
        __syncthreads();
    }
#pragma unroll
    for (int dt = 0; dt < 16; ++dt)
#pragma unroll
        for (int r = 0; r < 4; ++r) Pw[(lq * 4 + r) * 264 + dt * 16 + lr] = (bf16_t)f2bf(oacc[dt][r] * rinv[r]);
    asm volatile("s_waitcnt lgkmcnt(0)" ::: "memory");
#pragma unroll
    for (int i = 0; i < 8; ++i) { const int idx = i * 64 + l, row = idx >> 5, c8 = idx & 31; *(u32x4*)(O + (size_t)(R0 + row) * DM + h * 256 + c8 * 8) = *(const u32x4*)(Pw + row * 264 + c8 * 8); }
    asm volatile("s_waitcnt lgkmcnt(0)" ::: "memory");
#undef AT_LOADK
#undef AT_LOADV
#undef AT_STOREK
#undef AT_STOREV
}
__device__ __forceinline__ void attn_sample_unit(const Args& A, unsigned char* lds, int unit) {
    const int t = threadIdx.x, w = t >> 6, l = t & 63;
    const int b = unit >> 2, h = unit & 3;
    unsigned char* ws = A.ws;
    float* qs = (float*)lds; float* sc = qs + 256; float* red = sc + 256; float* po = red + 16;
    if (t < 256) qs[t] = bf2f(((const bf16_t*)(ws + WS_Q))[(size_t)(NPR + b) * DM + h * 256 + t]);
    __syncthreads();
    const float* Kc = A.in[5] + (size_t)b * 256 * 1024 + h * 256; const float* Vc = A.in[6] + (size_t)b * 256 * 1024 + h * 256;
    {
        const int rl = l >> 4, c16 = l & 15;
        f32x4 q4[4];
#pragma unroll
        for (int i = 0; i < 4; ++i) q4[i] = *(const f32x4*)(qs + i * 64 + c16 * 4);
#pragma unroll 4
        for (int p = 0; p < 8; ++p) { const int m = p * 32 + w * 4 + rl; const float* kr = Kc + (size_t)m * 1024; float s = 0.f;
#pragma unroll
            for (int i = 0; i < 4; ++i) { const f32x4 kv = *(const f32x4*)(kr + i * 64 + c16 * 4); s += (kv[0] * q4[i][0] + kv[1] * q4[i][1]) + (kv[2] * q4[i][2] + kv[3] * q4[i][3]); }
            s += __shfl_xor(s, 1); s += __shfl_xor(s, 2); s += __shfl_xor(s, 4); s += __shfl_xor(s, 8);
            if (c16 == 0) sc[m] = s; }
    }
    __syncthreads();
    if (t < 256) { float v = sc[t]; float mx = v;
#pragma unroll
        for (int o = 1; o < 64; o <<= 1) mx = fmaxf(mx, __shfl_xor(mx, o));
        if (l == 0) red[w] = mx; }
    __syncthreads();
    const float gmx = fmaxf(fmaxf(red[0], red[1]), fmaxf(red[2], red[3]));
    float pv = 0.f;
    if (t < 256) { pv = __builtin_amdgcn_exp2f(sc[t] - gmx); const float s = wave_sum(pv); if (l == 0) red[8 + w] = s; }
    __syncthreads();
    if (t < 256) sc[t] = pv;
    const float inv = 1.0f / ((red[8] + red[9]) + (red[10] + red[11]));
    __syncthreads();
    {
        f32x4 o = (f32x4){0.f, 0.f, 0.f, 0.f};
#pragma unroll 8
        for (int i = 0; i < 32; ++i) { const int m = w * 32 + i; const f32x4 vv = *(const f32x4*)(Vc + (size_t)m * 1024 + l * 4); o += vv * sc[m]; }
        *(f32x4*)(po + w * 256 + l * 4) = o;
    }
    __syncthreads();
    if (t < 256) { float o = 0.f;
#pragma unroll
        for (int i = 0; i < 8; ++i) o += po[i * 256 + t];
        ((bf16_t*)(ws + WS_O))[(size_t)(NPR + b) * DM + h * 256 + t] = (bf16_t)f2bf(o * inv); }
    __syncthreads();
}

template <int KIND>
__device__ __forceinline__ void sample_gemm(unsigned char* lds, const bf16_t* Asm, int lda, const bf16_t* Bt, int K, int unit, const float* base, float* out, bf16_t* outb, float* ss, float scale) {
    const int t = threadIdx.x, w = t >> 6, l = t & 63, lr = l & 15, lq = l >> 4;
    const int rb = unit & 3, cb = unit >> 2, kw = K >> 3, k0 = w * kw, nks = kw >> 5;
    f32x4 acc[2]; acc[0] = (f32x4){0.f, 0.f, 0.f, 0.f}; acc[1] = acc[0];
    const bf16_t* bp = Bt + (size_t)(cb * 16 + lr) * K + k0 + lq * 8;
    const bf16_t* ap = Asm + (size_t)(rb * 32 + lr) * lda + k0 + lq * 8;
#pragma unroll 2
    for (int ks = 0; ks < nks; ++ks) { const bf16x8 bb = *(const bf16x8*)(bp + ks * 32); const bf16x8 a0 = *(const bf16x8*)(ap + ks * 32), a1 = *(const bf16x8*)(ap + (size_t)16 * lda + ks * 32);
        acc[0] = MFMA16(a0, bb, acc[0]); acc[1] = MFMA16(a1, bb, acc[1]); }
    float* red = (float*)lds;
#pragma unroll
    for (int i = 0; i < 2; ++i)
#pragma unroll
        for (int r = 0; r < 4; ++r) red[(w * 32 + i * 16 + lq * 4 + r) * 16 + lr] = acc[i][r];
    __syncthreads();
    const int row = t >> 4, col = t & 15, grow = rb * 32 + row, gcol = cb * 16 + col;
    float v = 0.f;
#pragma unroll
    for (int i = 0; i < 8; ++i) v += red[(i * 32 + row) * 16 + col];
    if (KIND == 0) { const float val = base[(size_t)grow * DM + gcol] + v; out[(size_t)grow * DM + gcol] = val; if (outb) outb[(size_t)grow * DM + gcol] = (bf16_t)f2bf(val);
        float sq = val * val; sq += __shfl_xor(sq, 1); sq += __shfl_xor(sq, 2); sq += __shfl_xor(sq, 4); sq += __shfl_xor(sq, 8);
        if (col == 0) atomicAdd(ss + grow, sq);
    } else { const float rstd = __builtin_amdgcn_rsqf(ss[grow] * (1.0f / DM) + EPS); outb[(size_t)grow * DM + gcol] = (bf16_t)f2bf(v * rstd * scale); }
    __syncthreads();
}

__device__ __forceinline__ void final_norm(const Args& A, int G) {
    const int lane = threadIdx.x & 63, gw = blockIdx.x * 8 + (threadIdx.x >> 6), NGW = G * 8;
    const float* ss = (const float*)(A.ws + WS_SS3); const f32x4* gr = (const f32x4*)A.in[22] + lane;
    for (int m = gw; m < NVALID; m += NGW) { const float rstd = 1.0f / sqrtf(ss[m] * (1.f / DM) + EPS); f32x4* xr = (f32x4*)(A.out + (size_t)m * DM) + lane;
#pragma unroll
        for (int j = 0; j < 4; ++j) { const f32x4 v = xr[64 * j], gg = gr[64 * j]; xr[64 * j] = v * rstd * gg; } }
}

constexpr int NPHASES = 12;
#ifndef REPMASK
#define REPMASK 0
#endif
#define REPS(k) for (int rep_ = 0; rep_ < 1 + ((REPMASK >> (k)) & 1); ++rep_)
__global__ void __launch_bounds__(NTHREADS, 2) fwd_megakernel(Args args) {
    extern __shared__ __attribute__((aligned(16))) unsigned char lds[];
    cg::grid_group grid = cg::this_grid();
    const int G = gridDim.x, bx = blockIdx.x;
    unsigned char* ws = args.ws;
    PG8_LAS unsigned char* lds3 = (PG8_LAS unsigned char*)lds;
    const int lo = args.ph_lo, hi = args.ph_hi;
#define IN(k) (lo <= (k) && (k) < hi)
#define SEAM(k) do { if (IN(k) && IN((k) + 1)) xcd_barrier(bar); } while (0)
    if (lo < 0) grid.sync();
    volatile LAS unsigned* MISC = (volatile LAS unsigned*)(lds3 + LDS_BYTES - 64);
    if (threadIdx.x < 16) MISC[threadIdx.x] = 0u;
    __syncthreads();
    XcdBarrier bar = xcd_barrier_post((unsigned*)(ws + WS_BAR), MISC);
    if (IN(0)) REPS(0) { p0_prologue(args, lds, G); }
    SEAM(0);
    if (IN(1)) REPS(1) {
        {   pg8::Gemm g{(const bf16_t*)(ws + WS_H0), (const bf16_t*)(ws + WS_WIN), MT, NIN, DM}; pg8::StaticOrder S; S.init(MT, NIN, G, bx);
            pg8::EpiInProj E{(bf16_t*)(ws + WS_QQ), (bf16_t*)(ws + WS_KK), (bf16_t*)(ws + WS_VV), (bf16_t*)(ws + WS_GG), (float*)(ws + WS_LF), (float*)(ws + WS_UU), args.in[9]};
            pg8::gemm_phase<pg8::EpiInProj, pg8::StaticOrder, true, true>(lds3, g, S, E); }
        {   pg8::Gemm g{(const bf16_t*)(ws + WS_MEMH), (const bf16_t*)(ws + WS_WKV), MEMR, 2 * DM, DM}; pg8::StaticOrder S; S.init(MEMR, 2 * DM, G, (bx + G - (650 % G)) % G);
            pg8::EpiMemKV E{args.out + O_MK, args.out + O_MV, (bf16_t*)(ws + WS_KB)};
            pg8::gemm_phase<pg8::EpiMemKV, pg8::StaticOrder, true, true>(lds3, g, S, E); }
        {   pg8::Gemm g{(const bf16_t*)(ws + WS_WKV) + (size_t)DM * DM, (const bf16_t*)(ws + WS_MEMH), DM, MEMR, DM}; pg8::StaticOrder S; S.init(DM, MEMR, G, (bx + 2 * G - ((650 + 64) % G)) % G);
            pg8::EpiBf16Scale E{(bf16_t*)(ws + WS_VT), MEMR, nullptr, 1.0f};
            pg8::gemm_phase<pg8::EpiBf16Scale, pg8::StaticOrder, true, true>(lds3, g, S, E); }
    }
    SEAM(1);
    if (IN(2)) REPS(2) {
        for (int u = bx; u < 512 + 1024; u += G) { if (u < 512) hgrn_sample_unit(args, lds, u); else hgrn_local_unit(args, lds, u - 512); }
    }
    SEAM(2);
    if (IN(3)) { hgrn_scan(args, G); pool_states(args, G); }
    SEAM(3);
    if (IN(4)) REPS(4) {
        for (int u = bx; u < 1024 + 1032; u += G) { if (u < 1024) hgrn_out_unit(args, lds, u); else pool_unit(args, lds, u - 1024); }
    }
    SEAM(4);
    if (IN(5)) {
        pg8::Gemm g{(const bf16_t*)(ws + WS_MIX), (const bf16_t*)(ws + WS_WOUT), NPR, DM, DM}; pg8::StaticOrder S; S.init(NPR, DM, G, bx);
        pg8::EpiResid E{args.in[0], args.in[1], NPR, (float*)(ws + WS_X1), NPR, (bf16_t*)(ws + WS_H0), (float*)(ws + WS_SS1)};
        pg8::gemm_phase<pg8::EpiResid, pg8::StaticOrder, true, true>(lds3, g, S, E);
        for (int u = bx; u < 256; u += G) sample_gemm<0>(lds, (const bf16_t*)(ws + WS_MIX) + (size_t)NPR * DM, DM, (const bf16_t*)(ws + WS_WOUT), DM, u, args.in[1], (float*)(ws + WS_X1) + (size_t)NPR * DM, (bf16_t*)(ws + WS_H0) + (size_t)NPR * DM, (float*)(ws + WS_SS1) + NPR, 1.0f);
    }
    SEAM(5);
    if (IN(6)) REPS(6) {
        pg8::Gemm g{(const bf16_t*)(ws + WS_H0), (const bf16_t*)(ws + WS_WCQ), NPR, DM, DM}; pg8::StaticOrder S; S.init(NPR, DM, G, bx);
        pg8::EpiBf16Scale E{(bf16_t*)(ws + WS_Q), DM, (const float*)(ws + WS_SS1), 0.0625f * 1.4426950408889634f};
        pg8::gemm_phase<pg8::EpiBf16Scale, pg8::StaticOrder, true, true>(lds3, g, S, E);
        for (int u = bx; u < 256; u += G) sample_gemm<1>(lds, (const bf16_t*)(ws + WS_H0) + (size_t)NPR * DM, DM, (const bf16_t*)(ws + WS_WCQ), DM, u, nullptr, nullptr, (bf16_t*)(ws + WS_Q) + (size_t)NPR * DM, (float*)(ws + WS_SS1) + NPR, 0.0625f * 1.4426950408889634f);
    }
    SEAM(6);
    if (IN(7)) REPS(7) {
        for (int u = bx; u < 1024; u += G) { if (u < 512) attn_sample_unit(args, lds, u); else attn_prompt_unit(args, lds, u - 512); }
    }
    SEAM(7);
    if (IN(8)) {
        const float* X1 = (const float*)(ws + WS_X1);
        pg8::Gemm g{(const bf16_t*)(ws + WS_O), (const bf16_t*)(ws + WS_WCO), NPR, DM, DM}; pg8::StaticOrder S; S.init(NPR, DM, G, bx);
        pg8::EpiResid E{X1, X1 + (size_t)NPR * DM, NPR, (float*)(ws + WS_SL), NPR, (bf16_t*)(ws + WS_MIX), (float*)(ws + WS_SS2)};
        pg8::gemm_phase<pg8::EpiResid, pg8::StaticOrder, true, true>(lds3, g, S, E);
        for (int u = bx; u < 256; u += G) sample_gemm<0>(lds, (const bf16_t*)(ws + WS_O) + (size_t)NPR * DM, DM, (const bf16_t*)(ws + WS_WCO), DM, u, X1 + (size_t)NPR * DM, (float*)(ws + WS_SL) + (size_t)NPR * DM, (bf16_t*)(ws + WS_MIX) + (size_t)NPR * DM, (float*)(ws + WS_SS2) + NPR, 1.0f);
    }
    SEAM(8);
    if (IN(9)) REPS(9) {
        pg8::Gemm g{(const bf16_t*)(ws + WS_MIX), (const bf16_t*)(ws + WS_WFFI), MT, NFF2, DM}; pg8::StaticOrder S; S.init(MT, NFF2, G, bx);
        pg8::EpiSwiGLU E{(bf16_t*)(ws + WS_A), (const float*)(ws + WS_SS2)};
        pg8::gemm_phase<pg8::EpiSwiGLU, pg8::StaticOrder, true, true>(lds3, g, S, E);
    }
    SEAM(9);
    if (IN(10)) {
        const float* X2 = (const float*)(ws + WS_SL);
        pg8::Gemm g{(const bf16_t*)(ws + WS_A), (const bf16_t*)(ws + WS_WFFO), NPR, DM, DFF}; pg8::StaticOrder S; S.init(NPR, DM, G, bx);
        pg8::EpiResid E{X2, X2 + (size_t)NPR * DM, NPR, args.out, NPR, nullptr, (float*)(ws + WS_SS3)};
        pg8::gemm_phase<pg8::EpiResid, pg8::StaticOrder, true, true>(lds3, g, S, E);
        for (int u = bx; u < 256; u += G) sample_gemm<0>(lds, (const bf16_t*)(ws + WS_A) + (size_t)NPR * DFF, DFF, (const bf16_t*)(ws + WS_WFFO), DFF, u, X2 + (size_t)NPR * DM, args.out + O_YS, nullptr, (float*)(ws + WS_SS3) + NPR, 1.0f);
    }
    SEAM(10);
#ifdef EXTRA_SYNCS
    for (int i_ = 0; i_ < EXTRA_SYNCS; ++i_) xcd_barrier(bar);
#endif
    if (IN(11)) { final_norm(args, G); }
#undef IN
#undef SEAM
}

#ifndef MK_MULTI
#define MK_MULTI 0
#endif
extern "C" void kernel_launch(void* const* d_in, const int* in_sizes, int n_in, void* d_out, int out_size, void* d_ws, size_t ws_size, hipStream_t stream) {
    static int grid = 0;
    if (grid == 0) {
        if (n_in != 23 || ws_size < WS_END) { fprintf(stderr, "kernel_launch: unexpected n_in %d / ws_size %zu\n", n_in, ws_size); grid = -1; return; }
        int dev = 0, cus = 0, per_cu = 0;
        hipGetDevice(&dev); hipDeviceGetAttribute(&cus, hipDeviceAttributeMultiprocessorCount, dev);
        if (hipFuncSetAttribute((const void*)fwd_megakernel, hipFuncAttributeMaxDynamicSharedMemorySize, LDS_BYTES) != hipSuccess) { fprintf(stderr, "kernel_launch: hipFuncSetAttribute failed\n"); grid = -1; return; }
        hipOccupancyMaxActiveBlocksPerMultiprocessor(&per_cu, (const void*)fwd_megakernel, NTHREADS, LDS_BYTES);
        (void)hipGetLastError();
        if (per_cu < 1) { fprintf(stderr, "kernel_launch: occupancy query says %d blocks/CU\n", per_cu); per_cu = 1; }
        grid = cus;
    }
    if (grid < 0) return;
    Args a{};
    for (int i = 0; i < 23; ++i) a.in[i] = (const float*)d_in[i];
    a.out = (float*)d_out; a.ws = (unsigned char*)d_ws;
#if MK_MULTI
    for (int p = 0; p < NPHASES; ++p) { a.ph_lo = p; a.ph_hi = p + 1; hipLaunchKernelGGL(fwd_megakernel, dim3(grid), dim3(NTHREADS), LDS_BYTES, stream, a); }
#else
    a.ph_lo = 0; a.ph_hi = NPHASES;
    if (hipMemsetAsync((char*)d_ws + WS_BAR, 0, BAR_BYTES, stream) != hipSuccess) { fprintf(stderr, "kernel_launch: memset failed\n"); return; }
    void* kargs[] = {&a};
    hipError_t e = hipLaunchCooperativeKernel((const void*)fwd_megakernel, dim3(grid), dim3(NTHREADS), kargs, LDS_BYTES, stream);
    if (e != hipSuccess) fprintf(stderr, "kernel_launch: cooperative launch failed: %s (grid %d)\n", hipGetErrorString(e), grid);
#endif
}
```

Baseline: 1.079 ms.

## Prefetch globals into registers, pad LDS, stage stores, add pool sample MFMA unit

Several independent changes. Epilogues and the HGRN and pool units now issue their global loads into registers before computing or writing LDS, so load latency overlaps. The cumsum LDS stride is padded to 129 to avoid bank conflicts. HGRN and pool outputs are staged through LDS so global stores are coalesced vectors, and the intra-chunk state is stored transposed in bf16 instead of fp32. A new MFMA-based unit replaces the per-token scalar pooling path for sample rows, and the RMSNorm and final norm loops handle several rows per wave. These changes raise register pressure, which may lower occupancy.

```diff
diff --git a/kernel.hip b/kernel.hip
--- a/kernel.hip
+++ b/kernel.hip
@@ -114,12 +114,17 @@
     bf16_t* O; int ldc; const float* ss; float scale;
     __device__ __forceinline__ void operator()(const f32x4 (&acc)[2][2][4][2], const Unit& u, int wr, int wc, int fr, int fq) const {
         const int row0 = u.pm * BM + wr * 64 + fr;
+        float ssv[2][4];
+#pragma unroll
+        for (int ai = 0; ai < 2; ++ai)
+#pragma unroll
+            for (int m = 0; m < 4; ++m) ssv[ai][m] = ss ? ss[row0 + ai * HALF + m * 16] : 0.f;
 #pragma unroll
         for (int ai = 0; ai < 2; ++ai)
 #pragma unroll
             for (int m = 0; m < 4; ++m) {
                 const int row = row0 + ai * HALF + m * 16;
-                const float sc = ss ? scale * __builtin_amdgcn_rsqf(ss[row] * (1.0f / 1024.0f) + RMS_EPS) : scale;
+                const float sc = ss ? scale * __builtin_amdgcn_rsqf(ssv[ai][m] * (1.0f / 1024.0f) + RMS_EPS) : scale;
 #pragma unroll
                 for (int bj = 0; bj < 2; ++bj) {
                     const size_t off = (size_t)row * ldc + u.pn * BM + bj * HALF + wc * 32 + 8 * fq;
@@ -139,19 +144,23 @@
     __device__ __forceinline__ void operator()(const f32x4 (&acc)[2][2][4][2], const Unit& u, int wr, int wc, int fr, int fq) const {
         const int row0 = u.pm * BM + wr * 64 + fr;
 #pragma unroll
-        for (int ai = 0; ai < 2; ++ai)
+        for (int ai = 0; ai < 2; ++ai) {
+            f32x4 pre[4][2][2];
+#pragma unroll
+            for (int m = 0; m < 4; ++m) { const int row = row0 + ai * HALF + m * 16;
+                const float* bp = row < 16384 ? baseP + (size_t)row * 1024 : baseS + (size_t)(row - 16384) * 1024; const bool bok = row < base_rows;
+#pragma unroll
+                for (int bj = 0; bj < 2; ++bj) { const int col = u.pn * BM + bj * HALF + wc * 32 + 8 * fq;
+                    pre[m][bj][0] = (f32x4){0.f, 0.f, 0.f, 0.f}; pre[m][bj][1] = pre[m][bj][0];
+                    if (bok) { pre[m][bj][0] = *(const f32x4*)(bp + col); pre[m][bj][1] = *(const f32x4*)(bp + col + 4); } } }
 #pragma unroll
             for (int m = 0; m < 4; ++m) {
-                const int row = row0 + ai * HALF + m * 16;
-                const float* bp = row < 16384 ? baseP + (size_t)row * 1024 : baseS + (size_t)(row - 16384) * 1024;
-                const bool bok = row < base_rows, ook = row < out_rows;
+                const int row = row0 + ai * HALF + m * 16; const bool ook = row < out_rows;
                 float s = 0.f;
 #pragma unroll
                 for (int bj = 0; bj < 2; ++bj) {
                     const int col = u.pn * BM + bj * HALF + wc * 32 + 8 * fq;
-                    f32x4 b0 = (f32x4){0.f, 0.f, 0.f, 0.f}, b1 = b0;
-                    if (bok) { b0 = *(const f32x4*)(bp + col); b1 = *(const f32x4*)(bp + col + 4); }
-                    const f32x4 v0 = acc[ai][bj][m][0] + b0, v1 = acc[ai][bj][m][1] + b1;
+                    const f32x4 v0 = acc[ai][bj][m][0] + pre[m][bj][0], v1 = acc[ai][bj][m][1] + pre[m][bj][1];
                     s += (v0[0] * v0[0] + v0[1] * v0[1]) + (v0[2] * v0[2] + v0[3] * v0[3]) + (v1[0] * v1[0] + v1[1] * v1[1]) + (v1[2] * v1[2] + v1[3] * v1[3]);
                     if (ook) { *(f32x4*)(out + (size_t)row * 1024 + col) = v0; *(f32x4*)(out + (size_t)row * 1024 + col + 4) = v1; }
                     if (outb) { u32x4 w; w.x = cvt_pk_bf16(v0[0], v0[1]); w.y = cvt_pk_bf16(v0[2], v0[3]); w.z = cvt_pk_bf16(v1[0], v1[1]); w.w = cvt_pk_bf16(v1[2], v1[3]); *(u32x4*)(outb + (size_t)row * 1024 + col) = w; }
@@ -159,6 +168,7 @@
                 s += __shfl_xor(s, 16); s += __shfl_xor(s, 32);
                 if (fq == 0) atomicAdd(ss + row, s);
             }
+        }
     }
 };
 
@@ -167,12 +177,17 @@
     bf16_t* ACT; const float* ss;
     __device__ __forceinline__ void operator()(const f32x4 (&acc)[2][2][4][2], const Unit& u, int wr, int wc, int fr, int fq) const {
         const int row0 = u.pm * BM + wr * 64 + fr;
+        float ssv[2][4];
+#pragma unroll
+        for (int ai = 0; ai < 2; ++ai)
+#pragma unroll
+            for (int m = 0; m < 4; ++m) ssv[ai][m] = ss[row0 + ai * HALF + m * 16];
 #pragma unroll
         for (int ai = 0; ai < 2; ++ai)
 #pragma unroll
             for (int m = 0; m < 4; ++m) {
                 const int row = row0 + ai * HALF + m * 16;
-                const float r = __builtin_amdgcn_rsqf(ss[row] * (1.0f / 1024.0f) + RMS_EPS);
+                const float r = __builtin_amdgcn_rsqf(ssv[ai][m] * (1.0f / 1024.0f) + RMS_EPS);
 #pragma unroll
                 for (int bj = 0; bj < 2; ++bj) {
                     const int J = u.pn * 128 + bj * 64 + wc * 16 + 4 * fq;
@@ -416,8 +431,11 @@
 template <int MODE>
 __device__ __forceinline__ void tr_item(const float* W, int K, int N, bf16_t* WT, const float* gk, float* scr, int item, int lane) {
     const int nblk = N / 32, kb = item / nblk, nb = item % nblk, k0 = 64 * kb, n0 = 32 * nb;
-#pragma unroll 8
-    for (int i = 0; i < 32; ++i) { const int kk = 2 * i + (lane >> 5); scr[kk * 33 + (lane & 31)] = W[(size_t)(k0 + kk) * N + n0 + (lane & 31)]; }
+    float wv[32];
+#pragma unroll
+    for (int i = 0; i < 32; ++i) { const int kk = 2 * i + (lane >> 5); wv[i] = W[(size_t)(k0 + kk) * N + n0 + (lane & 31)]; }
+#pragma unroll
+    for (int i = 0; i < 32; ++i) { const int kk = 2 * i + (lane >> 5); scr[kk * 33 + (lane & 31)] = wv[i]; }
     asm volatile("s_waitcnt lgkmcnt(0)" ::: "memory");
     const int c = lane & 7;
     float g8[8];
@@ -442,6 +460,23 @@
 #pragma unroll
     for (int j = 0; j < 4; ++j) { const f32x4 gg = gr[64 * j];
         o8[64 * j] = (unsigned long long)pk2(v[j].x * rstd * gg.x, v[j].y * rstd * gg.y) | ((unsigned long long)pk2(v[j].z * rstd * gg.z, v[j].w * rstd * gg.w) << 32); }
+}
+__device__ __forceinline__ void rms_row2_to_bf16(const float* xrow, const float* g, bf16_t* orow, int lane) {
+    const f32x4* xr = (const f32x4*)xrow + lane; const f32x4* gr = (const f32x4*)g + lane;
+    f32x4 v[2][4]; float s[2] = {0.f, 0.f};
+#pragma unroll
+    for (int r = 0; r < 2; ++r)
+#pragma unroll
+        for (int j = 0; j < 4; ++j) v[r][j] = xr[r * 256 + 64 * j];
+#pragma unroll
+    for (int r = 0; r < 2; ++r)
+#pragma unroll
+        for (int j = 0; j < 4; ++j) s[r] += (v[r][j].x * v[r][j].x + v[r][j].y * v[r][j].y) + (v[r][j].z * v[r][j].z + v[r][j].w * v[r][j].w);
+#pragma unroll
+    for (int r = 0; r < 2; ++r) { const float rstd = 1.0f / sqrtf(wave_sum(s[r]) * (1.f / DM) + EPS); unsigned long long* o8 = (unsigned long long*)(orow + (size_t)r * DM) + lane;
+#pragma unroll
+        for (int j = 0; j < 4; ++j) { const f32x4 gg = gr[64 * j];
+            o8[64 * j] = (unsigned long long)pk2(v[r][j].x * rstd * gg.x, v[r][j].y * rstd * gg.y) | ((unsigned long long)pk2(v[r][j].z * rstd * gg.z, v[r][j].w * rstd * gg.w) << 32); } }
 }
 __device__ __forceinline__ void p0_prologue(const Args& A, unsigned char* lds, int G) {
     const int tid = threadIdx.x, lane = tid & 63, wave = tid >> 6;
@@ -462,7 +497,7 @@
         { const int g = r >> 3; tr_item<0>(A.in[11] + (size_t)g * 128 * 128, 128, 128, (bf16_t*)(ws + WS_PMIX) + (size_t)g * 128 * 128, nullptr, scr, r & 7, lane); }
     }
     bf16_t* H0 = (bf16_t*)(ws + WS_H0);
-    for (int m = gw; m < NVALID; m += NGW) { const float* xr = m < NPR ? A.in[0] + (size_t)m * DM : A.in[1] + (size_t)(m - NPR) * DM; rms_row_to_bf16(xr, A.in[7], H0 + (size_t)m * DM, lane); }
+    for (int m = gw * 2; m < NVALID; m += NGW * 2) { const float* xr = m < NPR ? A.in[0] + (size_t)m * DM : A.in[1] + (size_t)(m - NPR) * DM; rms_row2_to_bf16(xr, A.in[7], H0 + (size_t)m * DM, lane); }
     bf16_t* MEMH = (bf16_t*)(ws + WS_MEMH);
     for (int m = gw; m < MEMR; m += NGW) rms_row_to_bf16(A.in[2] + (size_t)m * DM, A.in[14], MEMH + (size_t)m * DM, lane);
     const int gt = blockIdx.x * NTHREADS + tid, NGT = G * NTHREADS;
@@ -471,21 +506,28 @@
     for (int i = gt; i < MT; i += NGT) { ((float*)(ws + WS_SS1))[i] = 0.f; ((float*)(ws + WS_SS2))[i] = 0.f; ((float*)(ws + WS_SS3))[i] = 0.f; }
 }
 
-constexpr int L_BC = 0, L_TOT = 32768, L_QM = 34816, L_KM = 52224, L_VT = 69632, L_SP = 88064, L_AL = 122880, L_PART = 132096;
-__device__ __forceinline__ void hgrn_cumsum(const float* LF, int R0, int C0, float* Bc, float* tot, int t) {
-#pragma unroll
-    for (int i = 0; i < 4; ++i) { const int idx = i * 512 + t, s = idx >> 5, k4 = idx & 31; *(f32x4*)(Bc + s * 128 + k4 * 4) = *(const f32x4*)(LF + (size_t)(R0 + s) * HW + C0 + k4 * 4); }
+constexpr int BS = 129;
+constexpr int L_BC = 0, L_TOT = 33024, L_QM = 35072, L_KM = 52480, L_VT = 69888, L_SP = 88320, L_AL = 123136, L_PART = 132352, L_EM = 132864;
+constexpr size_t WS_SPT = WS_X1;
+__device__ __forceinline__ void hgrn_lf_load(f32x4 (&lf)[4], const float* LF, int R0, int C0, int t) {
+#pragma unroll
+    for (int i = 0; i < 4; ++i) { const int idx = i * 512 + t, s = idx >> 5, k4 = idx & 31; lf[i] = *(const f32x4*)(LF + (size_t)(R0 + s) * HW + C0 + k4 * 4); }
+}
+__device__ __forceinline__ void hgrn_cumsum(const f32x4 (&lf)[4], float* Bc, float* tot, int t) {
+#pragma unroll
+    for (int i = 0; i < 4; ++i) { const int idx = i * 512 + t, s = idx >> 5, k4 = idx & 31; const f32x4 v = lf[i];
+        float* d = Bc + s * BS + k4 * 4; d[0] = v[0]; d[1] = v[1]; d[2] = v[2]; d[3] = v[3]; }
     __syncthreads();
     const int seg = t >> 7, k = t & 127; float run = 0.f;
 #pragma unroll
-    for (int i = 0; i < 16; ++i) { run += Bc[(seg * 16 + i) * 128 + k]; Bc[(seg * 16 + i) * 128 + k] = run; }
+    for (int i = 0; i < 16; ++i) { run += Bc[(seg * 16 + i) * BS + k]; Bc[(seg * 16 + i) * BS + k] = run; }
     tot[seg * 128 + k] = run;
     __syncthreads();
     float off = 0.f;
 #pragma unroll
     for (int j = 0; j < 3; ++j) off += (j < seg) ? tot[j * 128 + k] : 0.f;
 #pragma unroll
-    for (int i = 0; i < 16; ++i) Bc[(seg * 16 + i) * 128 + k] += off;
+    for (int i = 0; i < 16; ++i) Bc[(seg * 16 + i) * BS + k] += off;
     __syncthreads();
 }
 __device__ __forceinline__ void hgrn_local_unit(const Args& A, unsigned char* lds, int unit) {
@@ -494,13 +536,17 @@
     unsigned char* ws = A.ws;
     float* Bc = (float*)(lds + L_BC); float* tot = (float*)(lds + L_TOT);
     bf16_t* kdT = (bf16_t*)(lds + L_QM); bf16_t* vT = (bf16_t*)(lds + L_VT);
-    hgrn_cumsum((const float*)(ws + WS_LF), R0, C0, Bc, tot, t);
     const bf16_t* KK = (const bf16_t*)(ws + WS_KK); const bf16_t* VV = (const bf16_t*)(ws + WS_VV);
-#pragma unroll
-    for (int i = 0; i < 2; ++i) { const int idx = (i * 512 + t) * 8, s = idx >> 7, k0 = idx & 127;
-        const u32x4 kk = *(const u32x4*)(KK + (size_t)(R0 + s) * HW + C0 + k0), vv = *(const u32x4*)(VV + (size_t)(R0 + s) * HW + C0 + k0);
-#pragma unroll
-        for (int j = 0; j < 8; ++j) { const float e = __expf(Bc[63 * 128 + k0 + j] - Bc[s * 128 + k0 + j]);
+    f32x4 lf[4]; u32x4 kkr[2], vvr[2];
+    hgrn_lf_load(lf, (const float*)(ws + WS_LF), R0, C0, t);
+#pragma unroll
+    for (int i = 0; i < 2; ++i) { const int k0 = (w + 8 * i) * 8; kkr[i] = *(const u32x4*)(KK + (size_t)(R0 + l) * HW + C0 + k0); vvr[i] = *(const u32x4*)(VV + (size_t)(R0 + l) * HW + C0 + k0); }
+    hgrn_cumsum(lf, Bc, tot, t);
+#pragma unroll
+    for (int i = 0; i < 2; ++i) { const int s = l, k0 = (w + 8 * i) * 8;
+        const u32x4 kk = kkr[i], vv = vvr[i];
+#pragma unroll
+        for (int j = 0; j < 8; ++j) { const float e = __expf(Bc[63 * BS + k0 + j] - Bc[s * BS + k0 + j]);
             kdT[(k0 + j) * 72 + s] = (bf16_t)f2bf(bfe(kk, j) * e); vT[(k0 + j) * 72 + s] = bfr(vv, j); } }
     __syncthreads();
     f32x4 acc[8];
@@ -510,38 +556,49 @@
     for (int ks = 0; ks < 2; ++ks) { const bf16x8 a = *(const bf16x8*)(kdT + (16 * w + lr) * 72 + ks * 32 + lq * 8);
 #pragma unroll
         for (int vt = 0; vt < 8; ++vt) { const bf16x8 bb = *(const bf16x8*)(vT + (16 * vt + lr) * 72 + ks * 32 + lq * 8); acc[vt] = MFMA16(a, bb, acc[vt]); } }
-    float* SL = (float*)(ws + WS_SL) + (size_t)unit * 16384;
-#pragma unroll
-    for (int vt = 0; vt < 8; ++vt)
-#pragma unroll
-        for (int r = 0; r < 4; ++r) SL[(16 * w + lq * 4 + r) * 128 + 16 * vt + lr] = acc[vt][r];
-    if (t < 128) ((float*)(ws + WS_DEC))[unit * 128 + t] = __expf(Bc[63 * 128 + t]);
+    float* SLT = (float*)(ws + WS_SL) + (size_t)unit * 16384;
+#pragma unroll
+    for (int vt = 0; vt < 8; ++vt) *(f32x4*)(SLT + (16 * vt + lr) * 128 + 16 * w + lq * 4) = acc[vt];
+    if (t < 128) ((float*)(ws + WS_DEC))[unit * 128 + t] = __expf(Bc[63 * BS + t]);
     __syncthreads();
 }
 __device__ __forceinline__ void hgrn_out_unit(const Args& A, unsigned char* lds, int unit) {
     const int t = threadIdx.x, w = t >> 6, l = t & 63, lr = l & 15, lq = l >> 4;
     const int bh = unit >> 5, c = unit & 31, b = bh >> 2, h = bh & 3, R0 = b * SEQ + c * 64, C0 = h * 128;
     unsigned char* ws = A.ws;
-    float* Bc = (float*)(lds + L_BC); float* tot = (float*)(lds + L_TOT); float* part = (float*)(lds + L_PART);
+    float* Bc = (float*)(lds + L_BC); float* tot = (float*)(lds + L_TOT); float* part = (float*)(lds + L_PART); float* em = (float*)(lds + L_EM);
     bf16_t* qm = (bf16_t*)(lds + L_QM); bf16_t* km = (bf16_t*)(lds + L_KM); bf16_t* vT = (bf16_t*)(lds + L_VT); bf16_t* spT = (bf16_t*)(lds + L_SP); bf16_t* aL = (bf16_t*)(lds + L_AL);
-    hgrn_cumsum((const float*)(ws + WS_LF), R0, C0, Bc, tot, t);
     const bf16_t* QQ = (const bf16_t*)(ws + WS_QQ); const bf16_t* KK = (const bf16_t*)(ws + WS_KK); const bf16_t* VV = (const bf16_t*)(ws + WS_VV);
+    f32x4 lf[4]; u32x4 qqr[2], kkr[2], vvr[2], spr[4], ggr[2];
+    hgrn_lf_load(lf, (const float*)(ws + WS_LF), R0, C0, t);
+#pragma unroll
+    for (int i = 0; i < 2; ++i) { const int idx = (i * 512 + t) * 8, s = idx >> 7, k0 = idx & 127; const size_t go = (size_t)(R0 + s) * HW + C0 + k0; qqr[i] = *(const u32x4*)(QQ + go); kkr[i] = *(const u32x4*)(KK + go);
+        vvr[i] = *(const u32x4*)(VV + (size_t)(R0 + l) * HW + C0 + (w + 8 * i) * 8); }
+    {   const bf16_t* SPT = (const bf16_t*)(ws + WS_SPT) + (size_t)unit * 16384;
+#pragma unroll
+        for (int i = 0; i < 4; ++i) { const int idx = i * 512 + t; spr[i] = *(const u32x4*)(SPT + (idx >> 4) * 128 + (idx & 15) * 8); }
+#pragma unroll
+        for (int hh = 0; hh < 2; ++hh) ggr[hh] = *(const u32x4*)((const bf16_t*)(ws + WS_GG) + (size_t)(R0 + (t >> 3)) * HW + C0 + (t & 7) * 16 + hh * 8); }
+    hgrn_cumsum(lf, Bc, tot, t);
+    if (t < 128) em[t] = __expf(Bc[31 * BS + t]);
 #pragma unroll
     for (int i = 0; i < 2; ++i) { const int idx = (i * 512 + t) * 8, s = idx >> 7, k0 = idx & 127;
-        const size_t go = (size_t)(R0 + s) * HW + C0 + k0;
-        const u32x4 qq = *(const u32x4*)(QQ + go), kk = *(const u32x4*)(KK + go), vv = *(const u32x4*)(VV + go);
+        const u32x4 qq = qqr[i], kk = kkr[i];
         float qv[8], kv[8];
 #pragma unroll
-        for (int j = 0; j < 8; ++j) { const float d = Bc[s * 128 + k0 + j] - Bc[31 * 128 + k0 + j];
-            qv[j] = bfe(qq, j) * __expf(d); kv[j] = bfe(kk, j) * __expf(-d); vT[(k0 + j) * 72 + s] = bfr(vv, j); }
+        for (int j = 0; j < 8; ++j) { const float d = Bc[s * BS + k0 + j] - Bc[31 * BS + k0 + j]; qv[j] = bfe(qq, j) * __expf(d); kv[j] = bfe(kk, j) * __expf(-d); }
         u32x4 o; o.x = pk2(qv[0], qv[1]); o.y = pk2(qv[2], qv[3]); o.z = pk2(qv[4], qv[5]); o.w = pk2(qv[6], qv[7]); *(u32x4*)(qm + s * 136 + k0) = o;
         o.x = pk2(kv[0], kv[1]); o.y = pk2(kv[2], kv[3]); o.z = pk2(kv[4], kv[5]); o.w = pk2(kv[6], kv[7]); *(u32x4*)(km + s * 136 + k0) = o; }
-    const float* SL = (const float*)(ws + WS_SL) + (size_t)unit * 16384;
-#pragma unroll
-    for (int i = 0; i < 8; ++i) { const int idx = i * 512 + t, k = idx >> 5, v4 = idx & 31; const f32x4 sv = *(const f32x4*)(SL + k * 128 + v4 * 4); const float em = __expf(Bc[31 * 128 + k]);
-#pragma unroll
-        for (int j = 0; j < 4; ++j) spT[(v4 * 4 + j) * 136 + k] = (bf16_t)f2bf(sv[j] * em); }
-    __syncthreads();
+#pragma unroll
+    for (int i = 0; i < 2; ++i) { const int s = l, k0 = (w + 8 * i) * 8; const u32x4 vv = vvr[i];
+#pragma unroll
+        for (int j = 0; j < 8; ++j) vT[(k0 + j) * 72 + s] = bfr(vv, j); }
+    __syncthreads();
+    {
+#pragma unroll
+        for (int i = 0; i < 4; ++i) { const int idx = i * 512 + t, v = idx >> 4, k0 = (idx & 15) * 8; const u32x4 sv = spr[i];
+            u32x4 o; o.x = pk2(bfe(sv, 0) * em[k0], bfe(sv, 1) * em[k0 + 1]); o.y = pk2(bfe(sv, 2) * em[k0 + 2], bfe(sv, 3) * em[k0 + 3]); o.z = pk2(bfe(sv, 4) * em[k0 + 4], bfe(sv, 5) * em[k0 + 5]); o.w = pk2(bfe(sv, 6) * em[k0 + 6], bfe(sv, 7) * em[k0 + 7]);
+            *(u32x4*)(spT + v * 136 + k0) = o; } }
     {
         const int ct = w & 3;
         f32x4 a2[2]; a2[0] = (f32x4){0.f, 0.f, 0.f, 0.f}; a2[1] = a2[0];
@@ -567,31 +624,36 @@
     for (int ks = 0; ks < 2; ++ks) { const bf16x8 a = *(const bf16x8*)(aL + (16 * ct + lr) * 72 + ks * 32 + lq * 8);
 #pragma unroll
         for (int i = 0; i < 4; ++i) { const int vt = vh * 4 + i; const bf16x8 bb = *(const bf16x8*)(vT + (16 * vt + lr) * 72 + ks * 32 + lq * 8); o4[i] = MFMA16(a, bb, o4[i]); } }
+    float* ost = (float*)(lds + L_BC);
 #pragma unroll
     for (int r = 0; r < 4; ++r) { float s = 0.f;
 #pragma unroll
-        for (int i = 0; i < 4; ++i) s += o4[i][r] * o4[i][r];
+        for (int i = 0; i < 4; ++i) { s += o4[i][r] * o4[i][r]; ost[(16 * ct + lq * 4 + r) * 132 + (vh * 4 + i) * 16 + lr] = o4[i][r]; }
         s += __shfl_xor(s, 1); s += __shfl_xor(s, 2); s += __shfl_xor(s, 4); s += __shfl_xor(s, 8);
         if (lr == 0) part[vh * 64 + 16 * ct + lq * 4 + r] = s; }
     __syncthreads();
-    const float* hn = A.in[10]; const bf16_t* GG = (const bf16_t*)(ws + WS_GG); bf16_t* MIX = (bf16_t*)(ws + WS_MIX);
-#pragma unroll
-    for (int r = 0; r < 4; ++r) { const int cc = 16 * ct + lq * 4 + r; const float rstd = __builtin_amdgcn_rsqf((part[cc] + part[64 + cc]) * (1.0f / 128.0f) + EPS);
-#pragma unroll
-        for (int i = 0; i < 4; ++i) { const int v = (vh * 4 + i) * 16 + lr; const float g = bf2f(GG[(size_t)(R0 + cc) * HW + C0 + v]);
-            MIX[(size_t)(R0 + cc) * DM + C0 + v] = (bf16_t)f2bf(o4[i][r] * rstd * hn[C0 + v] * g); } }
+    {   const float* hn = A.in[10]; bf16_t* MIX = (bf16_t*)(ws + WS_MIX);
+        const int cc = t >> 3, v0 = (t & 7) * 16; const float rstd = __builtin_amdgcn_rsqf((part[cc] + part[64 + cc]) * (1.0f / 128.0f) + EPS);
+#pragma unroll
+        for (int hh = 0; hh < 2; ++hh) { const int v = v0 + hh * 8; const u32x4 g8 = ggr[hh];
+            const f32x4 oa = *(const f32x4*)(ost + cc * 132 + v), ob = *(const f32x4*)(ost + cc * 132 + v + 4), na = *(const f32x4*)(hn + C0 + v), nb = *(const f32x4*)(hn + C0 + v + 4);
+            u32x4 o; o.x = pk2(oa[0] * rstd * na[0] * bfe(g8, 0), oa[1] * rstd * na[1] * bfe(g8, 1)); o.y = pk2(oa[2] * rstd * na[2] * bfe(g8, 2), oa[3] * rstd * na[3] * bfe(g8, 3));
+            o.z = pk2(ob[0] * rstd * nb[0] * bfe(g8, 4), ob[1] * rstd * nb[1] * bfe(g8, 5)); o.w = pk2(ob[2] * rstd * nb[2] * bfe(g8, 6), ob[3] * rstd * nb[3] * bfe(g8, 7));
+            *(u32x4*)(MIX + (size_t)(R0 + cc) * DM + C0 + v) = o; } }
     __syncthreads();
 }
 __device__ __forceinline__ void hgrn_scan(const Args& A, int G) {
-    float* SLb = (float*)(A.ws + WS_SL); const float* DEC = (const float*)(A.ws + WS_DEC); float* outp = A.out + O_HP;
-    for (int e = blockIdx.x * NTHREADS + threadIdx.x; e < 32 * 4096; e += G * NTHREADS) { const int bh = e >> 12, i4 = e & 4095, k = i4 >> 5;
+    const f32x4* SLT = (const f32x4*)(A.ws + WS_SL); const f32x4* DEC4 = (const f32x4*)(A.ws + WS_DEC); u32x2v* SPT = (u32x2v*)(A.ws + WS_SPT); float* outp = A.out + O_HP;
+    for (int e = blockIdx.x * NTHREADS + threadIdx.x; e < 32 * 4096; e += G * NTHREADS) { const int bh = e >> 12, i4 = e & 4095, v = i4 >> 5, k4 = i4 & 31;
         f32x4 S = (f32x4){0.f, 0.f, 0.f, 0.f};
-        f32x4* p = (f32x4*)(SLb + (size_t)bh * 32 * 16384) + i4;
-        f32x4 cur = p[0];
-#pragma unroll 4
-        for (int c = 0; c < 32; ++c) { const f32x4 nxt = (c < 31) ? p[(size_t)(c + 1) * 4096] : cur; const float d = DEC[(bh * 32 + c) * 128 + k];
-            p[(size_t)c * 4096] = S; S = S * d + cur; cur = nxt; }
-        *((f32x4*)(outp + (size_t)bh * 16384) + i4) = S; }
+        const f32x4* p = SLT + (size_t)bh * 32 * 4096 + i4; u32x2v* q = SPT + (size_t)bh * 32 * 4096 + i4; const f32x4* dp = DEC4 + (size_t)bh * 32 * 32 + k4;
+#pragma unroll
+        for (int hf = 0; hf < 2; ++hf) { f32x4 loc[16], dd[16];
+#pragma unroll
+            for (int c = 0; c < 16; ++c) { loc[c] = p[(size_t)(hf * 16 + c) * 4096]; dd[c] = dp[(hf * 16 + c) * 32]; }
+#pragma unroll
+            for (int c = 0; c < 16; ++c) { u32x2v o; o.x = pk2(S[0], S[1]); o.y = pk2(S[2], S[3]); q[(size_t)(hf * 16 + c) * 4096] = o; S = S * dd[c] + loc[c]; } }
+        float* ob = outp + (size_t)bh * 16384 + (k4 * 4) * 128 + v; ob[0] = S[0]; ob[128] = S[1]; ob[256] = S[2]; ob[384] = S[3]; }
 }
 __device__ __forceinline__ void pool_states(const Args& A, int G) {
     const float* UU = (const float*)(A.ws + WS_UU);
@@ -605,15 +667,18 @@
     unsigned char* ws = A.ws;
     float* qs = (float*)lds; float* ks = qs + 128; float* fs = ks + 128; float* vs = fs + 128; float* po = vs + 128;
     float* red = po + 16 * 128;
+    const float* S0 = A.in[3] + (size_t)unit * 16384; float* S1 = A.out + O_HS + (size_t)unit * 16384;
+    f32x4 sreg[8];
+#pragma unroll
+    for (int i = 0; i < 8; ++i) sreg[i] = *(const f32x4*)(S0 + ((t >> 5) * 8 + i) * 128 + (t & 31) * 4);
     if (t < 128) { const size_t go = (size_t)row * HW + C0 + t;
         qs[t] = bf2f(((const bf16_t*)(ws + WS_QQ))[go]); ks[t] = bf2f(((const bf16_t*)(ws + WS_KK))[go]); fs[t] = __expf(((const float*)(ws + WS_LF))[go]); vs[t] = bf2f(((const bf16_t*)(ws + WS_VV))[go]); }
     __syncthreads();
     const int v4 = t & 31, kg = t >> 5;
-    const float* S0 = A.in[3] + (size_t)unit * 16384; float* S1 = A.out + O_HS + (size_t)unit * 16384;
     const f32x4 vv = *(const f32x4*)(vs + v4 * 4);
     f32x4 o = (f32x4){0.f, 0.f, 0.f, 0.f};
 #pragma unroll
-    for (int i = 0; i < 8; ++i) { const int k = kg * 8 + i; const f32x4 s = *(const f32x4*)(S0 + k * 128 + v4 * 4); const f32x4 sn = s * fs[k] + vv * ks[k]; *(f32x4*)(S1 + k * 128 + v4 * 4) = sn; o += sn * qs[k]; }
+    for (int i = 0; i < 8; ++i) { const int k = kg * 8 + i; const f32x4 s = sreg[i]; const f32x4 sn = s * fs[k] + vv * ks[k]; *(f32x4*)(S1 + k * 128 + v4 * 4) = sn; o += sn * qs[k]; }
     *(f32x4*)(po + kg * 128 + v4 * 4) = o;
     __syncthreads();
     float ov = 0.f;
@@ -634,17 +699,23 @@
     unsigned char* ws = A.ws;
     float* ext = (float*)(lds + LP_EXT); bf16_t* pl = (bf16_t*)(lds + LP_PL); bf16_t* mx = (bf16_t*)(lds + LP_MX);
     const float* UU = (const float*)(ws + WS_UU);
+    u32x4 mreg[4]; f32x4 ereg[5];
     {
         const bf16_t* PM = (const bf16_t*)(ws + WS_PMIX) + (size_t)g * 16384;
 #pragma unroll
-        for (int i = 0; i < 4; ++i) { const int idx = i * 512 + t, d = idx >> 4, c8 = idx & 15; *(u32x4*)(mx + d * 136 + c8 * 8) = *(const u32x4*)(PM + d * 128 + c8 * 8); }
+        for (int i = 0; i < 4; ++i) { const int idx = i * 512 + t, d = idx >> 4, c8 = idx & 15; mreg[i] = *(const u32x4*)(PM + d * 128 + c8 * 8); }
+        { const int b = tt >> 5, t0 = (tt & 31) * 64;
+#pragma unroll
+            for (int i5 = 0; i5 < 5; ++i5) { const int idx = i5 * 512 + t, i = idx >> 5, c4 = idx & 31; const int tp = t0 - 15 + i;
+                ereg[i5] = (f32x4){0.f, 0.f, 0.f, 0.f}; if (idx < 79 * 32 && tp >= 0) ereg[i5] = *(const f32x4*)(UU + (size_t)(b * SEQ + tp) * HW + g * 128 + c4 * 4); } }
+#pragma unroll
+        for (int i = 0; i < 4; ++i) { const int idx = i * 512 + t, d = idx >> 4, c8 = idx & 15; *(u32x4*)(mx + d * 136 + c8 * 8) = mreg[i]; }
     }
     int rowbase;
-    if (tt < 256) {
+    {
         const int b = tt >> 5, t0 = (tt & 31) * 64; rowbase = b * SEQ + t0;
-        for (int idx = t; idx < 79 * 32; idx += NTHREADS) { const int i = idx >> 5, c4 = idx & 31; const int tp = t0 - 15 + i;
-            f32x4 v = (f32x4){0.f, 0.f, 0.f, 0.f}; if (tp >= 0) v = *(const f32x4*)(UU + (size_t)(b * SEQ + tp) * HW + g * 128 + c4 * 4);
-            *(f32x4*)(ext + i * 128 + c4 * 4) = v; }
+#pragma unroll
+        for (int i5 = 0; i5 < 5; ++i5) { const int idx = i5 * 512 + t, i = idx >> 5, c4 = idx & 31; if (idx < 79 * 32) *(f32x4*)(ext + i * 128 + c4 * 4) = ereg[i5]; }
         __syncthreads();
         const int cch = t & 127, tg = t >> 7;
 #pragma unroll 4
@@ -652,12 +723,6 @@
             for (int j = 0; j < win; ++j) s += ext[(15 + tok - j) * 128 + cch];
             const int cnt = min(t0 + tok + 1, win);
             pl[tok * 136 + cch] = (bf16_t)f2bf(s / (float)cnt - ext[(15 + tok) * 128 + cch]); }
-    } else {
-        const int sb0 = (tt - 256) * 64; rowbase = NPR + sb0;
-        const int cch = t & 127, tg = t >> 7;
-        for (int i = 0; i < 16; ++i) { const int tok = tg * 16 + i, sb = sb0 + tok; const float uv = UU[(size_t)(NPR + sb) * HW + g * 128 + cch]; float s = uv;
-            for (int j = 16 - win; j < 15; ++j) s += A.in[4][(size_t)(sb * 15 + j) * 512 + g * 128 + cch];
-            pl[tok * 136 + cch] = (bf16_t)f2bf(s / (float)win - uv); }
     }
     __syncthreads();
     const int ct = w & 3, dh = w >> 2;
@@ -669,10 +734,50 @@
 #pragma unroll
         for (int i = 0; i < 4; ++i) { const int dt = dh * 4 + i; const bf16x8 bb = *(const bf16x8*)(mx + (16 * dt + lr) * 136 + ks * 32 + lq * 8); o4[i] = MFMA16(a, bb, o4[i]); } }
     bf16_t* MIX = (bf16_t*)(ws + WS_MIX); const float* psc = A.in[12];
+    float* ost = (float*)(lds + LP_EXT);
 #pragma unroll
     for (int i = 0; i < 4; ++i) { const int d = (dh * 4 + i) * 16 + lr; const float sc = psc[g * 128 + d];
 #pragma unroll
-        for (int r = 0; r < 4; ++r) { const int tok = 16 * ct + lq * 4 + r; MIX[(size_t)(rowbase + tok) * DM + 512 + g * 128 + d] = (bf16_t)f2bf(o4[i][r] * sc); } }
+        for (int r = 0; r < 4; ++r) ost[(16 * ct + lq * 4 + r) * 132 + d] = o4[i][r] * sc; }
+    __syncthreads();
+    {   const int tok = t >> 3, d0 = (t & 7) * 16;
+#pragma unroll
+        for (int hh = 0; hh < 2; ++hh) { const f32x4 oa = *(const f32x4*)(ost + tok * 132 + d0 + hh * 8), ob = *(const f32x4*)(ost + tok * 132 + d0 + hh * 8 + 4);
+            u32x4 o; o.x = pk2(oa[0], oa[1]); o.y = pk2(oa[2], oa[3]); o.z = pk2(ob[0], ob[1]); o.w = pk2(ob[2], ob[3]);
+            *(u32x4*)(MIX + (size_t)(rowbase + tok) * DM + 512 + g * 128 + d0 + hh * 8) = o; } }
+    __syncthreads();
+}
+
+__device__ __forceinline__ void pool_sample_unit(const Args& A, unsigned char* lds, int unit) {
+    const int t = threadIdx.x, w = t >> 6, l = t & 63, lr = l & 15, lq = l >> 4;
+    const int su = unit >> 2, g = unit & 3, win = 2 << g;
+    unsigned char* ws = A.ws;
+    bf16_t* pl = (bf16_t*)(lds + LP_PL); bf16_t* mx = (bf16_t*)(lds + LP_MX);
+    const float* UU = (const float*)(ws + WS_UU);
+    const bf16_t* PM = (const bf16_t*)(ws + WS_PMIX) + (size_t)g * 16384;
+    u32x4 mreg[4];
+#pragma unroll
+    for (int i = 0; i < 4; ++i) { const int idx = i * 512 + t, d = idx >> 4, c8 = idx & 15; mreg[i] = *(const u32x4*)(PM + d * 128 + c8 * 8); }
+    const int cch = t & 127, sq = t >> 7;
+    const float psc_w = A.in[12][g * 128 + 16 * w + lr];
+#pragma unroll
+    for (int i = 0; i < 4; ++i) { const int tok = sq * 4 + i, sb = su * 16 + tok; const float uv = UU[(size_t)(NPR + sb) * HW + g * 128 + cch];
+        float pv[15];
+#pragma unroll
+        for (int j = 0; j < 15; ++j) pv[j] = A.in[4][(size_t)(sb * 15 + j) * 512 + g * 128 + cch];
+        float sacc = uv;
+#pragma unroll
+        for (int j = 0; j < 15; ++j) sacc += (j >= 16 - win) ? pv[j] : 0.f;
+        pl[tok * 136 + cch] = (bf16_t)f2bf(sacc / (float)win - uv); }
+#pragma unroll
+    for (int i = 0; i < 4; ++i) { const int idx = i * 512 + t, d = idx >> 4, c8 = idx & 15; *(u32x4*)(mx + d * 136 + c8 * 8) = mreg[i]; }
+    __syncthreads();
+    f32x4 acc = (f32x4){0.f, 0.f, 0.f, 0.f};
+#pragma unroll
+    for (int ks = 0; ks < 4; ++ks) { const bf16x8 a = *(const bf16x8*)(pl + lr * 136 + ks * 32 + lq * 8); const bf16x8 bb = *(const bf16x8*)(mx + (16 * w + lr) * 136 + ks * 32 + lq * 8); acc = MFMA16(a, bb, acc); }
+    bf16_t* MIX = (bf16_t*)(ws + WS_MIX);
+#pragma unroll
+    for (int r = 0; r < 4; ++r) MIX[(size_t)(NPR + su * 16 + lq * 4 + r) * DM + 512 + g * 128 + 16 * w + lr] = (bf16_t)f2bf(acc[r] * psc_w);
     __syncthreads();
 }
 
@@ -825,9 +930,19 @@
 __device__ __forceinline__ void final_norm(const Args& A, int G) {
     const int lane = threadIdx.x & 63, gw = blockIdx.x * 8 + (threadIdx.x >> 6), NGW = G * 8;
     const float* ss = (const float*)(A.ws + WS_SS3); const f32x4* gr = (const f32x4*)A.in[22] + lane;
-    for (int m = gw; m < NVALID; m += NGW) { const float rstd = 1.0f / sqrtf(ss[m] * (1.f / DM) + EPS); f32x4* xr = (f32x4*)(A.out + (size_t)m * DM) + lane;
-#pragma unroll
-        for (int j = 0; j < 4; ++j) { const f32x4 v = xr[64 * j], gg = gr[64 * j]; xr[64 * j] = v * rstd * gg; } }
+    f32x4 gg[4];
+#pragma unroll
+    for (int j = 0; j < 4; ++j) gg[j] = gr[64 * j];
+    for (int m0 = gw * 4; m0 < NVALID; m0 += NGW * 4) {
+        f32x4 v[4][4]; float sv[4];
+#pragma unroll
+        for (int r = 0; r < 4; ++r) { sv[r] = ss[m0 + r]; const f32x4* xr = (const f32x4*)(A.out + (size_t)(m0 + r) * DM) + lane;
+#pragma unroll
+            for (int j = 0; j < 4; ++j) v[r][j] = xr[64 * j]; }
+#pragma unroll
+        for (int r = 0; r < 4; ++r) { const float rstd = 1.0f / sqrtf(sv[r] * (1.f / DM) + EPS); f32x4* xr = (f32x4*)(A.out + (size_t)(m0 + r) * DM) + lane;
+#pragma unroll
+            for (int j = 0; j < 4; ++j) xr[64 * j] = v[r][j] * rstd * gg[j]; } }
 }
 
 constexpr int NPHASES = 12;
@@ -864,13 +979,15 @@
     }
     SEAM(1);
     if (IN(2)) REPS(2) {
-        for (int u = bx; u < 512 + 1024; u += G) { if (u < 512) hgrn_sample_unit(args, lds, u); else hgrn_local_unit(args, lds, u - 512); }
+        REPS(14) for (int u = bx; u < 512; u += G) hgrn_sample_unit(args, lds, u);
+        REPS(15) for (int u = bx; u < 1024; u += G) hgrn_local_unit(args, lds, u);
     }
     SEAM(2);
-    if (IN(3)) { hgrn_scan(args, G); pool_states(args, G); }
+    if (IN(3)) REPS(3) { hgrn_scan(args, G); pool_states(args, G); }
     SEAM(3);
     if (IN(4)) REPS(4) {
-        for (int u = bx; u < 1024 + 1032; u += G) { if (u < 1024) hgrn_out_unit(args, lds, u); else pool_unit(args, lds, u - 1024); }
+        REPS(12) for (int u = bx; u < 1024; u += G) hgrn_out_unit(args, lds, u);
+        REPS(13) for (int u = bx; u < 32 + 1024; u += G) { if (u < 32) pool_sample_unit(args, lds, u); else pool_unit(args, lds, u - 32); }
     }
     SEAM(4);
     if (IN(5)) {
```

Measured after the change: 984.2 us. 8.8% less time.
